# Performance work log

Measured on AMD Instinct MI355X. Metric: run time of the kernel, lower is better.

Reference implementation:

```python
"""Hybrid chunk-causal streaming-encoder layer with Hymba-style parallel head groups.

Per layer i:
  x += 1/2 * SwiGLU(RMSNorm(x))                                  (macaron half-FFN #1)
  h = RMSNorm(x);  [u | q | k | v] = h @ w_in                    (one combined input projection)
  y_ssm = GLU(S5(u))                                             (diagonal complex SSM head group)
  y_sb  = StickBreakingAttention(QKNorm(q), QKNorm(k), v)        (stick-breaking head group)
  x += concat(RMSNorm(y_ssm), RMSNorm(y_sb)) @ w_out             (one output projection)
  x += 1/2 * SwiGLU(RMSNorm(x))                                  (macaron half-FFN #2)
  x += RMSNorm((p[i] @ w_ple_proj) * sigmoid(RMSNorm(x) @ w_ple_gate))   (per-layer embedding)
Inputs: x (BATCH, SEQ, D_MODEL) f32, p (DEPTH, BATCH, SEQ, PLE_DIM) f32, parameters stacked over DEPTH.
Output: (BATCH, SEQ, D_MODEL).
"""
import math
import jax
import jax.numpy as jnp
from jax import lax

D_MODEL = 2048
BATCH = 8
SEQ = 4096
DEPTH = 1

CHUNK = 64
PLE_DIM = 256
MIX_WIDTH = D_MODEL
SSM_WIDTH = MIX_WIDTH // 2
SSM_GROUP = 16
SSM_GROUPS = SSM_WIDTH // SSM_GROUP
SSM_STATE = 64
SB_WIDTH = MIX_WIDTH - SSM_WIDTH
SB_HEAD_DIM = 128
SB_HEADS = SB_WIDTH // SB_HEAD_DIM
Q_BLOCK = 128
D_FF = ((8 * D_MODEL // 3 + 255) // 256) * 256
EPS = 1e-6
DT_MIN = 1e-3
DT_MAX = 1e-1
LAMBDA_RE_MAX = -1e-4


def rms_norm(x, gain):
    xf = x.astype(jnp.float32)
    y = xf * lax.rsqrt(jnp.mean(xf * xf, axis=-1, keepdims=True) + EPS)
    return (y * gain.astype(jnp.float32)).astype(x.dtype)


def swiglu(h, w_gate, w_up, w_down):
    return (jax.nn.silu(h @ w_gate) * (h @ w_up)) @ w_down


def _ssm_combine(left, right):
    a_l, b_l = left
    a_r, b_r = right
    return a_l * a_r, a_r * b_l + b_r


def s5_mixer(u, lam_re, lam_im, b_re, b_im, c_re, c_im, log_dt, d_skip, w_glu, b_glu):
    """u: (B, L, SSM_WIDTH) -> (B, L, SSM_WIDTH). Groups of 16 channels share one 64-dim complex diagonal state."""
    bsz, seq, _ = u.shape
    f32 = jnp.float32
    lam = lax.complex(jnp.minimum(lam_re.astype(f32), LAMBDA_RE_MAX), lam_im.astype(f32))
    dt = jnp.exp(log_dt.astype(f32))[:, None]
    lam_bar = jnp.exp(lam * dt)
    b_bar = ((lam_bar - 1.0) / lam)[:, :, None] * lax.complex(b_re.astype(f32), b_im.astype(f32))
    c = lax.complex(c_re.astype(f32), c_im.astype(f32))
    d = d_skip.astype(f32).reshape(SSM_GROUPS, SSM_GROUP)
    n_chunks = seq // CHUNK
    u_c = u.astype(f32).reshape(bsz, n_chunks, CHUNK, SSM_GROUPS, SSM_GROUP).transpose(1, 0, 2, 3, 4)
    a_chunk = jnp.broadcast_to(lam_bar, (bsz, CHUNK, SSM_GROUPS, SSM_STATE))

    def step(state, u_k):
        bu = jnp.einsum("bcgh,gph->bcgp", u_k, b_bar)
        a_cum, s_in = lax.associative_scan(_ssm_combine, (a_chunk, bu), axis=1)
        s = s_in + a_cum * state[:, None]
        y = jnp.real(jnp.einsum("bcgp,ghp->bcgh", s, c)) + d * u_k
        return s[:, -1], y

    state0 = jnp.zeros((bsz, SSM_GROUPS, SSM_STATE), jnp.complex64)
    _, y = lax.scan(step, state0, u_c)
    y = y.transpose(1, 0, 2, 3, 4).reshape(bsz, seq, SSM_WIDTH)
    z = jax.nn.gelu(y)
    out = z * jax.nn.sigmoid(z @ w_glu.astype(f32) + b_glu.astype(f32))
    return out.astype(u.dtype)


def stick_breaking_attention(q, k, v):
    """q, k, v: (B, H, L, Dh) -> (B, H, L, Dh). Strictly causal stick-breaking weights, no softmax, no positions."""
    f32 = jnp.float32
    seq = q.shape[2]
    scale = SB_HEAD_DIM ** -0.5
    qf, kf, vf = q.astype(f32), k.astype(f32), v.astype(f32)
    outs = []
    for blk in range(seq // Q_BLOCK):
        q0 = blk * Q_BLOCK
        k_end = q0 + Q_BLOCK
        z = jnp.einsum("bhqd,bhkd->bhqk", qf[:, :, q0:k_end], kf[:, :, :k_end]) * scale
        q_pos = q0 + jnp.arange(Q_BLOCK)[:, None]
        k_pos = jnp.arange(k_end)[None, :]
        before = k_pos < q_pos
        log_keep = jnp.where(before, jax.nn.log_sigmoid(-z), 0.0)
        log_pass = lax.cumsum(log_keep, axis=3, reverse=True) - log_keep
        w = jnp.where(before, jnp.exp(jax.nn.log_sigmoid(z) + log_pass), 0.0)
        outs.append(jnp.einsum("bhqk,bhkd->bhqd", w, vf[:, :, :k_end]))
    return jnp.concatenate(outs, axis=2).astype(q.dtype)


def setup_inputs(seed: int = 0) -> dict:
    key = jax.random.key(seed)
    ks = iter(jax.random.split(key, 40))
    D, F = D_MODEL, D_FF
    G, H, P = SSM_GROUPS, SSM_GROUP, SSM_STATE

    def nrm(shape, scale):
        return scale * jax.random.normal(next(ks), shape, jnp.float32)

    def gain(n):
        return 1.0 + nrm((DEPTH, n), 0.02)

    n_idx = jnp.arange(P, dtype=jnp.float32)
    return {
        "x": nrm((BATCH, SEQ, D), 1.0),
        "p": nrm((DEPTH, BATCH, SEQ, PLE_DIM), 1.0),
        "ffn1_norm": gain(D),
        "ffn1_w_gate": nrm((DEPTH, D, F), D ** -0.5),
        "ffn1_w_up": nrm((DEPTH, D, F), D ** -0.5),
        "ffn1_w_down": nrm((DEPTH, F, D), F ** -0.5),
        "mix_norm": gain(D),
        "w_in": nrm((DEPTH, D, SSM_WIDTH + 3 * SB_WIDTH), D ** -0.5),
        "ssm_lambda_re": -0.5 + nrm((DEPTH, G, P), 0.01),
        "ssm_lambda_im": math.pi * jnp.broadcast_to(n_idx, (DEPTH, G, P)) + nrm((DEPTH, G, P), 0.01),
        "ssm_b_re": nrm((DEPTH, G, P, H), (2 * H) ** -0.5),
        "ssm_b_im": nrm((DEPTH, G, P, H), (2 * H) ** -0.5),
        "ssm_c_re": nrm((DEPTH, G, H, P), (2 * P) ** -0.5),
        "ssm_c_im": nrm((DEPTH, G, H, P), (2 * P) ** -0.5),
        "ssm_log_dt": jax.random.uniform(next(ks), (DEPTH, G), jnp.float32, math.log(DT_MIN), math.log(DT_MAX)),
        "ssm_d": nrm((DEPTH, SSM_WIDTH), 1.0),
        "ssm_w_glu": nrm((DEPTH, SSM_WIDTH, SSM_WIDTH), SSM_WIDTH ** -0.5),
        "ssm_b_glu": nrm((DEPTH, SSM_WIDTH), 0.01),
        "q_norm": gain(SB_HEAD_DIM),
        "k_norm": gain(SB_HEAD_DIM),
        "out_norm_ssm": gain(SSM_WIDTH),
        "out_norm_sb": gain(SB_WIDTH),
        "w_out": nrm((DEPTH, MIX_WIDTH, D), MIX_WIDTH ** -0.5),
        "ffn2_norm": gain(D),
        "ffn2_w_gate": nrm((DEPTH, D, F), D ** -0.5),
        "ffn2_w_up": nrm((DEPTH, D, F), D ** -0.5),
        "ffn2_w_down": nrm((DEPTH, F, D), F ** -0.5),
        "ple_norm": gain(D),
        "w_ple_gate": nrm((DEPTH, D, D), D ** -0.5),
        "w_ple_proj": nrm((DEPTH, PLE_DIM, D), PLE_DIM ** -0.5),
        "ple_post_norm": gain(D),
    }


def reference(x, p, ffn1_norm, ffn1_w_gate, ffn1_w_up, ffn1_w_down, mix_norm, w_in,
              ssm_lambda_re, ssm_lambda_im, ssm_b_re, ssm_b_im, ssm_c_re, ssm_c_im,
              ssm_log_dt, ssm_d, ssm_w_glu, ssm_b_glu, q_norm, k_norm,
              out_norm_ssm, out_norm_sb, w_out, ffn2_norm, ffn2_w_gate, ffn2_w_up,
              ffn2_w_down, ple_norm, w_ple_gate, w_ple_proj, ple_post_norm):
    bsz, seq, _ = x.shape
    for i in range(DEPTH):
        x = x + 0.5 * swiglu(rms_norm(x, ffn1_norm[i]), ffn1_w_gate[i], ffn1_w_up[i], ffn1_w_down[i])

        h = rms_norm(x, mix_norm[i])
        proj = h @ w_in[i]
        u = proj[..., :SSM_WIDTH]
        q = proj[..., SSM_WIDTH:SSM_WIDTH + SB_WIDTH].reshape(bsz, seq, SB_HEADS, SB_HEAD_DIM)
        k = proj[..., SSM_WIDTH + SB_WIDTH:SSM_WIDTH + 2 * SB_WIDTH].reshape(bsz, seq, SB_HEADS, SB_HEAD_DIM)
        v = proj[..., SSM_WIDTH + 2 * SB_WIDTH:].reshape(bsz, seq, SB_HEADS, SB_HEAD_DIM)

        y_ssm = s5_mixer(u, ssm_lambda_re[i], ssm_lambda_im[i], ssm_b_re[i], ssm_b_im[i],
                         ssm_c_re[i], ssm_c_im[i], ssm_log_dt[i], ssm_d[i], ssm_w_glu[i], ssm_b_glu[i])

        q = rms_norm(q, q_norm[i]).transpose(0, 2, 1, 3)
        k = rms_norm(k, k_norm[i]).transpose(0, 2, 1, 3)
        y_sb = stick_breaking_attention(q, k, v.transpose(0, 2, 1, 3))
        y_sb = y_sb.transpose(0, 2, 1, 3).reshape(bsz, seq, SB_WIDTH)

        mixed = jnp.concatenate([rms_norm(y_ssm, out_norm_ssm[i]), rms_norm(y_sb, out_norm_sb[i])], axis=-1)
        x = x + mixed @ w_out[i]

        x = x + 0.5 * swiglu(rms_norm(x, ffn2_norm[i]), ffn2_w_gate[i], ffn2_w_up[i], ffn2_w_down[i])

        gate = jax.nn.sigmoid(rms_norm(x, ple_norm[i]) @ w_ple_gate[i])
        e = (p[i] @ w_ple_proj[i]) * gate
        x = x + rms_norm(e, ple_post_norm[i])
    return x
```

## Files before the change

kernel.hip:

```cpp
#include <hip/hip_runtime.h>
#include <hip/hip_cooperative_groups.h>
#include <cstdio>
#include <cstdint>
namespace cg = cooperative_groups;
namespace pg8 {
#define PG8_LAS __attribute__((address_space(3)))
typedef unsigned short bf16_t;
typedef short bf16x8 __attribute__((ext_vector_type(8)));
typedef float f32x4 __attribute__((ext_vector_type(4)));
typedef unsigned u32x4 __attribute__((ext_vector_type(4)));
constexpr int BM = 256, BK = 64, HALF = 128, HTB = HALF * BK * 2  , STAGE_BYTES = 8 * HTB, NXCD = 8, WGM = 8;

__host__ __device__ __forceinline__ int lds_byte(int r, int c) { const int st = (r >> 4) * 2 + (c >> 5), rr = r & 15, cc = c & 31, ob = rr * 64 + cc * 2; return st * 1024 + (ob ^ (((ob >> 9) & 1) << 5)); }
__host__ __device__ __forceinline__ void stage_rc(int b, int& R, int& C) { const int st = b / 1024, sb = b % 1024, swz = sb ^ (((sb >> 9) & 1) << 5); R = (st >> 1) * 16 + swz / 64; C = (st & 1) * 32 + (swz % 64) / 2; }
__host__ __device__ __forceinline__ int perm32(int rho) { const int n = rho >> 4, i = rho & 15; return 8 * (i >> 2) + 4 * n + (i & 3); }

struct Unit { int pm, pn, kh; };
struct Gemm { const bf16_t* A; const bf16_t* Bt; int M, N, K, KU; };

struct StaticOrder {
    int nM, nN, nwg, G, c;
    __host__ __device__ void init(int M, int N, int G_, int c_) { nM = M / BM; nN = N / BM; nwg = nM * nN; G = G_; c = c_; }
    __host__ __device__ bool next(int i, Unit& u) const {
        const long L = (long)i * G + c; if (L >= nwg) return false;
        int wgid = (int)L; { const int q = nwg / NXCD, r = nwg % NXCD, xcd = wgid % NXCD, off = wgid / NXCD; wgid = (xcd < r ? xcd * (q + 1) : r * (q + 1) + (xcd - r) * q) + off; }
        const int nig = WGM * nN, gid = wgid / nig, fm = gid * WGM, gsz = (nM - fm) < WGM ? (nM - fm) : WGM;
        u.pm = fm + ((wgid % nig) % gsz); u.pn = (wgid % nig) / gsz; u.kh = 0; return true;
    }
    __device__ __forceinline__ void a_ready(const Unit&) const {}
    __device__ __forceinline__ void done(const Unit&) const {}
};

__device__ __forceinline__ unsigned cvt_pk_bf16(float lo, float hi) { unsigned r; asm volatile("v_cvt_pk_bf16_f32 %0, %1, %2" : "=v"(r) : "v"(lo), "v"(hi)); return r; }
struct SplitOrder {
    StaticOrder base;
    __device__ bool next(int i, Unit& u) const { const bool r = base.next(i >> 1, u); u.kh = i & 1; return r; }
    __device__ __forceinline__ void a_ready(const Unit&) const {}
    __device__ __forceinline__ void done(const Unit&) const {}
};
typedef float f32x2 __attribute__((ext_vector_type(2)));
__device__ __forceinline__ float rstd_of(float ss, float inv_n) { return __builtin_amdgcn_rsqf(ss * inv_n + 1e-6f); }
__device__ __forceinline__ float sigmoid_f(float v) { return __builtin_amdgcn_rcpf(1.0f + __builtin_amdgcn_exp2f(-1.4426950408889634f * v)); }
__device__ __forceinline__ float bf_lo(unsigned w) { return __uint_as_float(w << 16); }
__device__ __forceinline__ float bf_hi(unsigned w) { return __uint_as_float(w & 0xffff0000u); }
__device__ __forceinline__ u32x4 pack8(const f32x4 a, const f32x4 b) { u32x4 w; w.x = cvt_pk_bf16(a[0], a[1]); w.y = cvt_pk_bf16(a[2], a[3]); w.z = cvt_pk_bf16(b[0], b[1]); w.w = cvt_pk_bf16(b[2], b[3]); return w; }
__device__ __forceinline__ float sumsq4(const f32x4 a) { return (a[0] * a[0] + a[1] * a[1]) + (a[2] * a[2] + a[3] * a[3]); }

struct EpiSwiGLU {
    static constexpr bool PERM = true, AFTER_DRAIN = false, MID = false;
    bf16_t* O; const float* ss; int ldo;
    __device__ __forceinline__ void operator()(f32x4 (&acc)[2][2][4][2], const Unit& u, int wr, int wc, int fr, int fq) const {
        const int row0 = u.pm * BM + wr * 64 + fr, col0 = u.pn * HALF + wc * 32 + 8 * fq;
#pragma unroll
        for (int ai = 0; ai < 2; ++ai)
#pragma unroll
            for (int m = 0; m < 4; ++m) {
                const int row = row0 + ai * HALF + m * 16; const float r = rstd_of(ss[row], 1.0f / 2048.0f);
                f32x4 o[2];
#pragma unroll
                for (int n = 0; n < 2; ++n) { const f32x4 g = acc[ai][0][m][n] * r, uu = acc[ai][1][m][n] * r;
#pragma unroll
                    for (int e = 0; e < 4; ++e) o[n][e] = g[e] * uu[e] * sigmoid_f(g[e]); }
                *(u32x4*)(O + (size_t)row * ldo + col0) = pack8(o[0], o[1]);
            }
    }
    __device__ __forceinline__ void mid(f32x4 (&)[2][2][4][2], const Unit&, int, int) const {}
};

template <int MODE, bool XF32> struct EpiResid {
    static constexpr bool PERM = true, AFTER_DRAIN = false, MID = (MODE == 1);
    const float* xin; bf16_t* xb; float* ssout; const float* ssa; const float* ssb;
    __device__ __forceinline__ void mid(f32x4 (&acc)[2][2][4][2], const Unit& u, int wr, int fr) const {
        {
            const int row0 = u.pm * BM + wr * 64 + fr;
#pragma unroll
            for (int ai = 0; ai < 2; ++ai)
#pragma unroll
                for (int m = 0; m < 4; ++m) { const int row = row0 + ai * HALF + m * 16;
                    const float ra = rstd_of(ssa[row], 1.0f / 1024.0f), rb = rstd_of(ssb[row], 1.0f / 1024.0f), ratio = ra * __builtin_amdgcn_rcpf(rb);
#pragma unroll
                    for (int bj = 0; bj < 2; ++bj)
#pragma unroll
                        for (int n = 0; n < 2; ++n) acc[ai][bj][m][n] = acc[ai][bj][m][n] * ratio;
                    asm volatile("" ::: "memory"); }
        }
    }
    __device__ __forceinline__ void operator()(f32x4 (&acc)[2][2][4][2], const Unit& u, int wr, int wc, int fr, int fq) const {
        if (MODE == 1 && u.kh == 0) { mid(acc, u, wr, fr); return; }
        const int row0 = u.pm * BM + wr * 64 + fr, col0 = u.pn * BM + wc * 32 + 8 * fq;
#pragma unroll
        for (int ai = 0; ai < 2; ++ai)
#pragma unroll
            for (int m = 0; m < 4; ++m) {
                const int row = row0 + ai * HALF + m * 16; const size_t off = (size_t)row * 2048 + col0;
                float sc = 0.5f; if constexpr (MODE == 1) sc = rstd_of(ssb[row], 1.0f / 1024.0f);
                float q = 0.f;
#pragma unroll
                for (int bj = 0; bj < 2; ++bj) {
                    f32x4 x0, x1;
                    if constexpr (XF32) { x0 = *(const f32x4*)(xin + off + bj * HALF); x1 = *(const f32x4*)(xin + off + bj * HALF + 4); }
                    else { const u32x4 xw = *(const u32x4*)(xb + off + bj * HALF); x0 = (f32x4){bf_lo(xw.x), bf_hi(xw.x), bf_lo(xw.y), bf_hi(xw.y)}; x1 = (f32x4){bf_lo(xw.z), bf_hi(xw.z), bf_lo(xw.w), bf_hi(xw.w)}; }
                    const f32x4 v0 = x0 + acc[ai][bj][m][0] * sc, v1 = x1 + acc[ai][bj][m][1] * sc;
                    *(u32x4*)(xb + off + bj * HALF) = pack8(v0, v1);
                    q += sumsq4(v0) + sumsq4(v1);
                }
                q += __shfl_xor(q, 16); q += __shfl_xor(q, 32);
                if (fq == 0 && ssout) atomicAdd(ssout + row, q);
                asm volatile("" ::: "memory");
            }
    }
};

struct EpiWin {
    static constexpr bool PERM = true, AFTER_DRAIN = false, MID = false;
    const float* ss; bf16_t *UG, *Q, *K, *V; const float *gq, *gk; PG8_LAS float* xch;
    __device__ __forceinline__ void mid(f32x4 (&)[2][2][4][2], const Unit&, int, int) const {}
    __device__ __forceinline__ void operator()(f32x4 (&acc)[2][2][4][2], const Unit& u, int wr, int wc, int fr, int fq) const {
        const int row0 = u.pm * BM + wr * 64 + fr, seg = u.pn >> 2, lc0 = (u.pn & 3) * BM + wc * 32 + 8 * fq; const float* ssr = ss + row0;
        if (seg == 0) {
#pragma unroll
            for (int ai = 0; ai < 2; ++ai)
#pragma unroll
                for (int m = 0; m < 4; ++m) { const float r = rstd_of(ssr[ai * HALF + m * 16], 1.0f / 2048.0f); const int row = row0 + ai * HALF + m * 16, b = row >> 12, t = row & 4095;
#pragma unroll
                    for (int bj = 0; bj < 2; ++bj) { const int col = lc0 + bj * HALF, g = col >> 4, half = (col >> 3) & 1;
                        *(u32x4*)(UG + ((size_t)((b * 64 + g) * 4096 + t) * 16 + 8 * half)) = pack8(acc[ai][bj][m][0] * r, acc[ai][bj][m][1] * r); } }
        } else if (seg == 3) {
#pragma unroll
            for (int ai = 0; ai < 2; ++ai)
#pragma unroll
                for (int m = 0; m < 4; ++m) { const float r = rstd_of(ssr[ai * HALF + m * 16], 1.0f / 2048.0f); const int row = row0 + ai * HALF + m * 16;
#pragma unroll
                    for (int bj = 0; bj < 2; ++bj) *(u32x4*)(V + (size_t)row * 1024 + lc0 + bj * HALF) = pack8(acc[ai][bj][m][0] * r, acc[ai][bj][m][1] * r); }
        } else {
#pragma unroll
            for (int ai = 0; ai < 2; ++ai)
#pragma unroll
                for (int m = 0; m < 4; ++m) { const int rl = ai * HALF + wr * 64 + m * 16 + fr;
#pragma unroll
                    for (int bj = 0; bj < 2; ++bj) { float q = sumsq4(acc[ai][bj][m][0]) + sumsq4(acc[ai][bj][m][1]); q += __shfl_xor(q, 16); q += __shfl_xor(q, 32);
                        if (fq == 0) xch[rl * 8 + bj * 4 + wc] = q; } }
            asm volatile("s_waitcnt lgkmcnt(0)" ::: "memory"); __builtin_amdgcn_s_barrier(); asm volatile("" ::: "memory");
            const float* gain = (seg == 1) ? gq : gk; bf16_t* dst = (seg == 1) ? Q : K;
            const float osc = (seg == 1) ? (0.08838834764831845f * 1.4426950408889634f) : 1.0f;
            const int d0 = wc * 32 + 8 * fq;
            const f32x4 g0 = *(const f32x4*)(gain + d0) * osc, g1 = *(const f32x4*)(gain + d0 + 4) * osc;
#pragma unroll
            for (int ai = 0; ai < 2; ++ai)
#pragma unroll
                for (int m = 0; m < 4; ++m) { const int rl = ai * HALF + wr * 64 + m * 16 + fr, row = u.pm * BM + rl;
                    const float epr = 1e-6f * (ssr[ai * HALF + m * 16] * (1.0f / 2048.0f) + 1e-6f);
#pragma unroll
                    for (int bj = 0; bj < 2; ++bj) { const f32x4 p = *(const PG8_LAS f32x4*)(xch + rl * 8 + bj * 4);
                        const float rq = __builtin_amdgcn_rsqf(((p[0] + p[1]) + (p[2] + p[3])) * (1.0f / 128.0f) + epr);
                        *(u32x4*)(dst + (size_t)row * 1024 + lc0 + bj * HALF) = pack8(acc[ai][bj][m][0] * g0 * rq, acc[ai][bj][m][1] * g1 * rq); } }
        }
    }
};

struct EpiGlu {
    static constexpr bool PERM = true, AFTER_DRAIN = false, MID = false;
    const bf16_t* Z; const float* bias; bf16_t* Y; float* ssout;
    __device__ __forceinline__ void mid(f32x4 (&)[2][2][4][2], const Unit&, int, int) const {}
    __device__ __forceinline__ void operator()(f32x4 (&acc)[2][2][4][2], const Unit& u, int wr, int wc, int fr, int fq) const {
        const int row0 = u.pm * BM + wr * 64 + fr, col0 = u.pn * BM + wc * 32 + 8 * fq;
        f32x4 bv[2][2];
#pragma unroll
        for (int bj = 0; bj < 2; ++bj)
#pragma unroll
            for (int n = 0; n < 2; ++n) bv[bj][n] = *(const f32x4*)(bias + col0 + bj * HALF + 4 * n);
#pragma unroll
        for (int ai = 0; ai < 2; ++ai)
#pragma unroll
            for (int m = 0; m < 4; ++m) { const int row = row0 + ai * HALF + m * 16; float q = 0.f;
#pragma unroll
                for (int bj = 0; bj < 2; ++bj) { const u32x4 zb = *(const u32x4*)(Z + (size_t)row * 1024 + col0 + bj * HALF);
                    const f32x4 z0 = {bf_lo(zb.x), bf_hi(zb.x), bf_lo(zb.y), bf_hi(zb.y)}, z1 = {bf_lo(zb.z), bf_hi(zb.z), bf_lo(zb.w), bf_hi(zb.w)};
                    const f32x4 a0 = acc[ai][bj][m][0] + bv[bj][0], a1 = acc[ai][bj][m][1] + bv[bj][1]; f32x4 y0, y1;
#pragma unroll
                    for (int e = 0; e < 4; ++e) { y0[e] = z0[e] * sigmoid_f(a0[e]); y1[e] = z1[e] * sigmoid_f(a1[e]); }
                    *(u32x4*)(Y + (size_t)row * 2048 + col0 + bj * HALF) = pack8(y0, y1); q += sumsq4(y0) + sumsq4(y1); }
                q += __shfl_xor(q, 16); q += __shfl_xor(q, 32);
                if (fq == 0) atomicAdd(ssout + row, q);
                asm volatile("" ::: "memory"); }
    }
};

struct EpiPle {
    static constexpr bool PERM = true, AFTER_DRAIN = false, MID = false;
    const bf16_t* PP; const float* ss; bf16_t* E; float* ssout;
    __device__ __forceinline__ void mid(f32x4 (&)[2][2][4][2], const Unit&, int, int) const {}
    __device__ __forceinline__ void operator()(f32x4 (&acc)[2][2][4][2], const Unit& u, int wr, int wc, int fr, int fq) const {
        const int row0 = u.pm * BM + wr * 64 + fr, col0 = u.pn * BM + wc * 32 + 8 * fq;
#pragma unroll
        for (int ai = 0; ai < 2; ++ai)
#pragma unroll
            for (int m = 0; m < 4; ++m) { const int row = row0 + ai * HALF + m * 16; const float r = rstd_of(ss[row], 1.0f / 2048.0f); float q = 0.f;
#pragma unroll
                for (int bj = 0; bj < 2; ++bj) { const u32x4 pb = *(const u32x4*)(PP + (size_t)row * 2048 + col0 + bj * HALF);
                    const f32x4 p0 = {bf_lo(pb.x), bf_hi(pb.x), bf_lo(pb.y), bf_hi(pb.y)}, p1 = {bf_lo(pb.z), bf_hi(pb.z), bf_lo(pb.w), bf_hi(pb.w)};
                    const f32x4 a0 = acc[ai][bj][m][0] * r, a1 = acc[ai][bj][m][1] * r; f32x4 y0, y1;
#pragma unroll
                    for (int e = 0; e < 4; ++e) { y0[e] = p0[e] * sigmoid_f(a0[e]); y1[e] = p1[e] * sigmoid_f(a1[e]); }
                    *(u32x4*)(E + (size_t)row * 2048 + col0 + bj * HALF) = pack8(y0, y1); q += sumsq4(y0) + sumsq4(y1); }
                q += __shfl_xor(q, 16); q += __shfl_xor(q, 32);
                if (fq == 0) atomicAdd(ssout + row, q);
                asm volatile("" ::: "memory"); }
    }
};

struct EpiPlain {
    static constexpr bool PERM = true, AFTER_DRAIN = false, MID = false;
    bf16_t* O; int ldo;
    __device__ __forceinline__ void mid(f32x4 (&)[2][2][4][2], const Unit&, int, int) const {}
    __device__ __forceinline__ void operator()(f32x4 (&acc)[2][2][4][2], const Unit& u, int wr, int wc, int fr, int fq) const {
        const int row0 = u.pm * BM + wr * 64 + fr, col0 = u.pn * BM + wc * 32 + 8 * fq;
#pragma unroll
        for (int ai = 0; ai < 2; ++ai)
#pragma unroll
            for (int m = 0; m < 4; ++m) { const int row = row0 + ai * HALF + m * 16;
#pragma unroll
                for (int bj = 0; bj < 2; ++bj) *(u32x4*)(O + (size_t)row * ldo + col0 + bj * HALF) = pack8(acc[ai][bj][m][0], acc[ai][bj][m][1]); }
    }
};
template <class Epi, class Sched, bool ALIGN_EPI = false, bool SP2 = false>
__device__ __forceinline__ void gemm_phase(PG8_LAS unsigned char* lds, const Gemm g, const Sched& S, const Epi& E, const int wave_s) {
    unsigned ones_ = ~0u; asm volatile("" : "+s"(ones_));
    const int lane = (int)__builtin_amdgcn_mbcnt_hi(ones_, __builtin_amdgcn_mbcnt_lo(ones_, 0u)), wid = wave_s, tid = wid * 64 + lane, wr = wid >> 2, wc = wid & 3, fr = lane & 15, fq = lane >> 4;
    const int K = g.K, nt = g.KU / BK;
    unsigned voffA[2], voffB[2];
#pragma unroll
    for (int i = 0; i < 2; ++i) { int R, C; stage_rc(tid * 16 + i * 8192, R, C); const int Rb = Epi::PERM ? ((R & ~31) + perm32(R & 31)) : R;
        voffA[i] = (unsigned)(R * K + C) * 2u; voffB[i] = (unsigned)(Rb * K + C) * 2u; }
    const size_t kstep = (size_t)(BK * 2);
    const size_t hstep = (size_t)HALF * K * 2;
    const size_t tstep = 2 * hstep;
    const unsigned ldsw = (unsigned)wid * 1024u;
    const int aoff = lds_byte(wr * 64 + fr, fq * 8), boff = lds_byte(wc * 32 + fr, fq * 8);
#define PG8_SA(b, h) (((b) * 2 + (h)) * HTB)
#define PG8_SB(b, h) ((4 + (b) * 2 + (h)) * HTB)
#define PG8_STAGE(bufoff, gbase, voff) do { _Pragma("unroll") for (int _i = 0; _i < 2; ++_i) \
        __builtin_amdgcn_global_load_lds((const unsigned*)((const char*)(gbase) + (voff)[_i]), (PG8_LAS unsigned*)(lds + (bufoff) + ldsw + _i * 8192), 16, 0, 0); } while (0)
#define PG8_LDA(dst, b, h) do { _Pragma("unroll") for (int m = 0; m < 4; ++m) _Pragma("unroll") for (int k = 0; k < 2; ++k) dst[m][k] = *(const PG8_LAS bf16x8*)(lds + PG8_SA(b, h) + aoff + m * 2048 + k * 1024); } while (0)
#define PG8_LDB(dst, b, h) do { _Pragma("unroll") for (int n = 0; n < 2; ++n) _Pragma("unroll") for (int k = 0; k < 2; ++k) dst[n][k] = *(const PG8_LAS bf16x8*)(lds + PG8_SB(b, h) + boff + n * 2048 + k * 1024); } while (0)
#define PG8_MMA(ai, bj, At, Bt) do { __builtin_amdgcn_s_setprio(1); _Pragma("unroll") for (int m = 0; m < 4; ++m) _Pragma("unroll") for (int n = 0; n < 2; ++n) _Pragma("unroll") for (int k = 0; k < 2; ++k) \
        acc[ai][bj][m][n] = __builtin_amdgcn_mfma_f32_16x16x32_bf16(Bt[n][k], At[m][k], acc[ai][bj][m][n], 0, 0, 0); __builtin_amdgcn_s_setprio(0); } while (0)
#define PG8_WAIT_V(n) asm volatile("s_waitcnt vmcnt(" #n ")" ::: "memory")
#define PG8_WAIT_L(n) asm volatile("s_waitcnt lgkmcnt(" #n ")" ::: "memory")
#define PG8_BAR __builtin_amdgcn_s_barrier()
#define PG8_SCHED __builtin_amdgcn_sched_barrier(0)
    Unit cur, nxt; int ui = 0;
    if (!S.next(0, cur)) return;
    f32x4 acc[2][2][4][2];
#pragma unroll
    for (int a = 0; a < 2; ++a)
#pragma unroll
        for (int b = 0; b < 2; ++b)
#pragma unroll
            for (int m = 0; m < 4; ++m)
#pragma unroll
                for (int n = 0; n < 2; ++n) acc[a][b][m][n] = (f32x4){0.f, 0.f, 0.f, 0.f};
    bf16x8 At[4][2], B0[2][2], B1[2][2];
    const size_t khb = (size_t)g.KU * 2; const char* cA = (const char*)g.A + (size_t)cur.pm * tstep + cur.kh * khb; const char* cB = (const char*)g.Bt + (size_t)cur.pn * tstep + cur.kh * khb;
    S.a_ready(cur);
    if constexpr (SP2) {
        PG8_STAGE(PG8_SB(0, 0), cB, voffB); PG8_STAGE(PG8_SB(0, 1), cB + hstep, voffB); PG8_STAGE(PG8_SA(0, 0), cA, voffA); PG8_STAGE(PG8_SA(0, 1), cA + hstep, voffA);
        if (wr == 1) PG8_BAR;
        PG8_WAIT_V(2); PG8_BAR;
        PG8_STAGE(PG8_SB(1, 0), cB + kstep, voffB); PG8_STAGE(PG8_SA(1, 0), cA + kstep, voffA); PG8_STAGE(PG8_SB(1, 1), cB + hstep + kstep, voffB);
        PG8_WAIT_V(6); PG8_BAR;
    } else {
        PG8_STAGE(PG8_SB(0, 0), cB, voffB); PG8_STAGE(PG8_SA(0, 0), cA, voffA); PG8_STAGE(PG8_SB(0, 1), cB + hstep, voffB); PG8_STAGE(PG8_SA(0, 1), cA + hstep, voffA);
        if (wr == 1) PG8_BAR;
        PG8_WAIT_V(4); PG8_BAR;
        PG8_STAGE(PG8_SB(1, 0), cB + kstep, voffB); PG8_STAGE(PG8_SA(1, 0), cA + kstep, voffA); PG8_STAGE(PG8_SB(1, 1), cB + hstep + kstep, voffB);
        PG8_WAIT_V(6); PG8_BAR;
    }
    for (;;) {
        const bool has_next = S.next(ui + 1, nxt);
        const char* nA = has_next ? (const char*)g.A + (size_t)nxt.pm * tstep + nxt.kh * khb : cA; const char* nB = has_next ? (const char*)g.Bt + (size_t)nxt.pn * tstep + nxt.kh * khb : cB;
        for (int t = 0; t < nt; t += 2) {
            const bool last = (t == nt - 2);
            const char* a1 = cA + (size_t)(t + 1) * kstep;
            const char* a2 = last ? nA : cA + (size_t)(t + 2) * kstep; const char* b2 = last ? nB : cB + (size_t)(t + 2) * kstep;
            const char* a3 = a2 + kstep; const char* b3 = b2 + kstep;
            if (last && has_next) S.a_ready(nxt);
            if constexpr (SP2) {
            PG8_LDB(B0, 0, 0); PG8_LDB(B1, 0, 1); PG8_SCHED; PG8_LDA(At, 0, 0); PG8_STAGE(PG8_SA(1, 1), a1 + hstep, voffA);
            PG8_WAIT_V(8); PG8_WAIT_L(0); PG8_BAR; PG8_MMA(0, 0, At, B0); PG8_MMA(0, 1, At, B1); PG8_BAR; PG8_SCHED;
            PG8_LDA(At, 0, 1); PG8_STAGE(PG8_SB(0, 0), b2, voffB); PG8_STAGE(PG8_SB(0, 1), b2 + hstep, voffB); PG8_STAGE(PG8_SA(0, 0), a2, voffA);
            PG8_WAIT_V(8); PG8_WAIT_L(0); PG8_BAR; PG8_MMA(1, 0, At, B0); PG8_MMA(1, 1, At, B1); PG8_BAR; PG8_SCHED;
            PG8_LDB(B0, 1, 0); PG8_LDB(B1, 1, 1); PG8_SCHED; PG8_LDA(At, 1, 0); PG8_STAGE(PG8_SA(0, 1), a2 + hstep, voffA);
            PG8_WAIT_V(8); PG8_WAIT_L(0); PG8_BAR; PG8_MMA(0, 0, At, B0); PG8_MMA(0, 1, At, B1); PG8_BAR; PG8_SCHED;
            PG8_LDA(At, 1, 1); PG8_STAGE(PG8_SB(1, 0), b3, voffB); PG8_STAGE(PG8_SB(1, 1), b3 + hstep, voffB); PG8_STAGE(PG8_SA(1, 0), a3, voffA);
            PG8_WAIT_V(8); PG8_WAIT_L(0); PG8_BAR; PG8_MMA(1, 0, At, B0); PG8_MMA(1, 1, At, B1); PG8_BAR; PG8_SCHED;
            } else {
            PG8_LDB(B0, 0, 0); PG8_SCHED; PG8_LDA(At, 0, 0); PG8_STAGE(PG8_SA(1, 1), a1 + hstep, voffA);
            PG8_WAIT_L(8); PG8_BAR; PG8_WAIT_L(0); PG8_MMA(0, 0, At, B0); PG8_BAR; PG8_SCHED;
            PG8_LDB(B1, 0, 1); PG8_STAGE(PG8_SB(0, 0), b2, voffB);
            PG8_BAR; PG8_WAIT_L(0); PG8_MMA(0, 1, At, B1); PG8_BAR;
            PG8_LDA(At, 0, 1); PG8_STAGE(PG8_SA(0, 0), a2, voffA);
            PG8_BAR; PG8_WAIT_L(0); PG8_MMA(1, 0, At, B0); PG8_BAR; PG8_SCHED;
            PG8_STAGE(PG8_SB(0, 1), b2 + hstep, voffB);
            PG8_WAIT_V(6); PG8_BAR; PG8_MMA(1, 1, At, B1); PG8_BAR;
            PG8_LDB(B0, 1, 0); PG8_SCHED; PG8_LDA(At, 1, 0); PG8_STAGE(PG8_SA(0, 1), a2 + hstep, voffA);
            PG8_WAIT_L(8); PG8_BAR; PG8_WAIT_L(0); PG8_MMA(0, 0, At, B0); PG8_BAR; PG8_SCHED;
            PG8_LDB(B1, 1, 1); PG8_STAGE(PG8_SB(1, 0), b3, voffB);
            PG8_BAR; PG8_WAIT_L(0); PG8_MMA(0, 1, At, B1); PG8_BAR;
            PG8_LDA(At, 1, 1); PG8_STAGE(PG8_SA(1, 0), a3, voffA);
            PG8_BAR; PG8_WAIT_L(0); PG8_MMA(1, 0, At, B0); PG8_BAR; PG8_SCHED;
            PG8_STAGE(PG8_SB(1, 1), b3 + hstep, voffB);
            PG8_WAIT_V(6); PG8_BAR; PG8_MMA(1, 1, At, B1); PG8_BAR;
            }
        }
        if constexpr (ALIGN_EPI) { if (wr == 0) PG8_BAR; }
        if constexpr (!Epi::AFTER_DRAIN) { E(acc, cur, wr, wc, fr, fq); S.done(cur); }
        if (!has_next) break;
        if (!(Epi::MID && cur.kh == 0))
#pragma unroll
        for (int a = 0; a < 2; ++a)
#pragma unroll
            for (int b = 0; b < 2; ++b)
#pragma unroll
                for (int m = 0; m < 4; ++m)
#pragma unroll
                    for (int n = 0; n < 2; ++n) acc[a][b][m][n] = (f32x4){0.f, 0.f, 0.f, 0.f};
        cur = nxt; cA = nA; cB = nB; ++ui;
        if constexpr (ALIGN_EPI) { if (wr == 1) PG8_BAR; }
    }
    PG8_WAIT_V(0);
    if constexpr (!ALIGN_EPI) { if (wr == 0) PG8_BAR; }
    PG8_BAR;
    if constexpr (Epi::AFTER_DRAIN) { E.fused(acc, cur, wr, wc, fr, fq, lds, wid, lane); S.done(cur); }
#undef PG8_SA
#undef PG8_SB
#undef PG8_STAGE
#undef PG8_LDA
#undef PG8_LDB
#undef PG8_MMA
#undef PG8_WAIT_V
#undef PG8_WAIT_L
#undef PG8_BAR
#undef PG8_SCHED
}
}
constexpr int NWAVES = 8, NTHREADS = 512;
constexpr int DM = 2048, NB = 8, SEQ = 4096, MROWS = NB * SEQ, FF = 5632, PLE = 256;
constexpr int SSMW = 1024, NG = 64, GH = 16, NP = 64, SBW = 1024, NHEAD = 8, HD = 128, NIN = 4096;
constexpr size_t MiB = 1u << 20;
constexpr size_t WS_STAT = 0;
constexpr size_t WS_LAM8 = 1 * MiB;
constexpr size_t WS_SSMMAT = 2 * MiB;
constexpr size_t WS_WGU1 = 8 * MiB, WS_WD1 = 52 * MiB, WS_WIN = 74 * MiB, WS_WGLU = 90 * MiB, WS_WOUT = 92 * MiB, WS_WGU2 = 100 * MiB, WS_WD2 = 144 * MiB, WS_WPG = 166 * MiB, WS_WPP = 174 * MiB;
constexpr size_t WS_PB = 176 * MiB;
constexpr size_t WS_XB = 192 * MiB;
constexpr size_t WS_YMIX = 320 * MiB;
constexpr size_t WS_ACT = 448 * MiB;
constexpr size_t WS_UG = WS_ACT, WS_Q = WS_ACT + 64 * MiB, WS_K = WS_ACT + 128 * MiB, WS_V = WS_ACT + 192 * MiB, WS_Z = WS_ACT + 256 * MiB, WS_E = WS_ACT;
constexpr size_t WS_END = 800 * MiB;
enum { ST_SS1 = 0, ST_SS2, ST_SSM, ST_SB, ST_SS3, ST_SS4, ST_SSE, ST_N };
constexpr int RING_BYTES = 131072, XCH_OFF = RING_BYTES, LDS_BYTES = 147456;

#define GAS __attribute__((address_space(1)))
#define LAS __attribute__((address_space(3)))
typedef unsigned short bf16;
typedef unsigned v4u __attribute__((ext_vector_type(4)));
typedef unsigned v2u __attribute__((ext_vector_type(2)));
typedef float f32x4 __attribute__((ext_vector_type(4)));
typedef short bf16x8 __attribute__((ext_vector_type(8)));
#define LDS_WAIT() asm volatile("s_waitcnt lgkmcnt(0)" ::: "memory")
using pg8::cvt_pk_bf16;
__device__ __forceinline__ float wave_sum(float v) {
#pragma unroll
    for (int o = 1; o < 64; o <<= 1) v += __shfl_xor(v, o);
    return v;
}
__device__ __forceinline__ f32x4 mfma16(bf16x8 a, bf16x8 b, f32x4 c) { return __builtin_amdgcn_mfma_f32_16x16x32_bf16(a, b, c, 0, 0, 0); }

#ifndef MK_DUP
#define MK_DUP 0u
#endif
constexpr int P0_REP = 1 + (int)(MK_DUP & 1u), P4_REP = 1 + (int)((MK_DUP >> 4) & 1u);
__device__ __forceinline__ void tr_item(const float* W, int K, int N, const float* gain, bf16* WT, int k0, int n0, int dstrow, LAS float* scr, int lane) {
    const int c4 = lane & 15, r0 = lane >> 4;
#pragma unroll 4
    for (int i = 0; i < 16; ++i) { const int kk = 4 * i + r0; f32x4 v = *(const GAS f32x4*)(W + (size_t)(k0 + kk) * N + n0 + 4 * c4); if (gain) v = v * gain[k0 + kk];
        *(LAS f32x4*)(scr + kk * 64 + 4 * (c4 ^ (2 * ((kk >> 3) & 7)))) = v; }
    LDS_WAIT(); asm volatile("" ::: "memory");
    const int c = lane & 7;
#pragma unroll
    for (int ps = 0; ps < 2; ++ps) { const int ng = (lane >> 3) + 8 * ps; f32x4 v[8];
#pragma unroll
        for (int j = 0; j < 8; ++j) v[j] = *(const LAS f32x4*)(scr + (8 * c + j) * 64 + 4 * (ng ^ (2 * c)));
#pragma unroll
        for (int i = 0; i < 4; ++i) { v4u o; o.x = cvt_pk_bf16(v[0][i], v[1][i]); o.y = cvt_pk_bf16(v[2][i], v[3][i]); o.z = cvt_pk_bf16(v[4][i], v[5][i]); o.w = cvt_pk_bf16(v[6][i], v[7][i]);
            *(GAS v4u*)(WT + (size_t)(dstrow + 4 * ng + i) * K + k0 + 8 * c) = o; } }
    LDS_WAIT(); asm volatile("" ::: "memory");
}

struct In {
    const float *x, *p, *ffn1_norm, *ffn1_wg, *ffn1_wu, *ffn1_wd, *mix_norm, *w_in, *lam_re, *lam_im, *b_re, *b_im, *c_re, *c_im, *log_dt, *ssm_d, *w_glu, *b_glu, *q_norm, *k_norm,
        *on_ssm, *on_sb, *w_out, *ffn2_norm, *ffn2_wg, *ffn2_wu, *ffn2_wd, *ple_norm, *w_pg, *w_pp, *ple_post;
};

__device__ __forceinline__ void ssm_build(const In& in, unsigned char* ws, LAS unsigned char* lds, int g, int tid) {
    LAS float* PW = (LAS float*)lds;
    LAS float* CO = PW + 9 * 64 * 2;
    LAS float* CB = CO + 64 * 2;
    LAS float* KT = CB + 64 * 16 * 2;
    if (tid < 64) {
        const int p = tid; const float dt = expf(in.log_dt[g]); const float lr = fminf(in.lam_re[g * 64 + p], -1e-4f), li = in.lam_im[g * 64 + p];
        const float a = lr * dt, th = li * dt; float s1, c1; sincosf(th, &s1, &c1); const float ea = expf(a);
        const float l1r = ea * c1, l1i = ea * s1;
        float pr = 1.f, pi = 0.f;
#pragma unroll
        for (int t = 0; t <= 8; ++t) { PW[(t * 64 + p) * 2] = pr; PW[(t * 64 + p) * 2 + 1] = pi; const float nr = pr * l1r - pi * l1i, ni = pr * l1i + pi * l1r; pr = nr; pi = ni; }
        float* l8 = (float*)(ws + WS_LAM8) + (g * 64 + p) * 2; l8[0] = PW[(8 * 64 + p) * 2]; l8[1] = PW[(8 * 64 + p) * 2 + 1];
        const float sh = sinf(0.5f * th); const float nr = expm1f(a) * c1 - 2.f * sh * sh, ni = l1i;
        const float den = 1.f / (lr * lr + li * li);
        CO[p * 2] = (nr * lr + ni * li) * den; CO[p * 2 + 1] = (ni * lr - nr * li) * den;
    }
    __syncthreads();
    for (int i = tid; i < 1024; i += NTHREADS) { const int p = i >> 4; const float br = in.b_re[g * 1024 + i], bi = in.b_im[g * 1024 + i], cr = CO[p * 2], ci = CO[p * 2 + 1];
        CB[i * 2] = cr * br - ci * bi; CB[i * 2 + 1] = cr * bi + ci * br; }
    __syncthreads();
    for (int i = tid; i < 2048; i += NTHREADS) { const int tau = i >> 8, h = (i >> 4) & 15, h2 = i & 15; float s = 0.f;
        for (int p = 0; p < 64; ++p) { const float cr = in.c_re[g * 1024 + h * 64 + p], ci = in.c_im[g * 1024 + h * 64 + p], pr = PW[(tau * 64 + p) * 2], pi = PW[(tau * 64 + p) * 2 + 1];
            const float wr = cr * pr - ci * pi, wi = cr * pi + ci * pr; s += wr * CB[(p * 16 + h2) * 2] - wi * CB[(p * 16 + h2) * 2 + 1]; }
        KT[i] = s; }
    __syncthreads();
    bf16* Ms = (bf16*)(ws + WS_SSMMAT) + (size_t)g * 3 * 16384; bf16* Mi = Ms + 16384; bf16* Mo = Mi + 16384;
    for (int i = tid; i < 16384; i += NTHREADS) { const int r = i >> 7, c = i & 127;
        { const int p = r & 63, s = c >> 4, h2 = c & 15; const float pr = PW[((7 - s) * 64 + p) * 2], pi = PW[((7 - s) * 64 + p) * 2 + 1], br = CB[(p * 16 + h2) * 2], bi = CB[(p * 16 + h2) * 2 + 1];
          const float v = (r < 64) ? (pr * br - pi * bi) : (pr * bi + pi * br); Ms[i] = (bf16)(cvt_pk_bf16(v, 0.f) & 0xffffu); }
        { const int t = r >> 4, h = r & 15, s = c >> 4, h2 = c & 15; float v = 0.f; if (s <= t) { v = KT[((t - s) * 16 + h) * 16 + h2]; if (r == c) v += in.ssm_d[g * 16 + h]; } Mi[i] = (bf16)(cvt_pk_bf16(v, 0.f) & 0xffffu); }
        { const int t = r >> 4, h = r & 15, p = c & 63; const float cr = in.c_re[g * 1024 + h * 64 + p], ci = in.c_im[g * 1024 + h * 64 + p], pr = PW[((t + 1) * 64 + p) * 2], pi = PW[((t + 1) * 64 + p) * 2 + 1];
          const float v = (c < 64) ? (cr * pr - ci * pi) : -(cr * pi + ci * pr); Mo[i] = (bf16)(cvt_pk_bf16(v, 0.f) & 0xffffu); }
    }
    __syncthreads();
}

__device__ __forceinline__ void p0_prologue(const In& in, float* out, unsigned char* ws, LAS unsigned char* lds, int tid, int lane, int wave) {
    const int G = gridDim.x, bx = blockIdx.x;
    for (int g = bx; g < NG; g += G) ssm_build(in, ws, lds, g, tid);
    { float* st = (float*)(ws + WS_STAT) + MROWS; for (int i = bx * NTHREADS + tid; i < (ST_N - 1) * MROWS; i += G * NTHREADS) st[i] = 0.f; }
    LAS float* scr = (LAS float*)(lds + wave * 16384);
    const int gw = bx * NWAVES + wave, NGW = G * NWAVES;
    constexpr int I_GU = (DM / 64) * (FF / 64), I_D = (FF / 64) * (DM / 64), I_IN = (DM / 64) * (NIN / 64), I_GLU = (SSMW / 64) * (SSMW / 64), I_SQ = (DM / 64) * (DM / 64), I_PP = (PLE / 64) * (DM / 64);
    constexpr int NITEMS = 4 * I_GU + 2 * I_D + I_IN + I_GLU + 2 * I_SQ + I_PP;
#define TR_ITEM(NI, Wp, Kd, Nd, gainp, dstoff, MODE) \
        if (r < (NI)) { const int nbk = (Nd) / 64, kb = r / nbk, nb = r % nbk, k0 = 64 * kb, n0 = 64 * nb; \
            const int dr = (MODE) == 0 ? n0 : (n0 / 128) * 256 + (n0 % 128) + ((MODE) == 2 ? 128 : 0); \
            tr_item((Wp), (Kd), (Nd), (gainp), (bf16*)(ws + (dstoff)), k0, n0, dr, scr, lane); continue; } r -= (NI);
    for (int it = gw; it < NITEMS * P0_REP; it += NGW) {
        int r = it % NITEMS;
        TR_ITEM(I_GU, in.ffn1_wg, DM, FF, in.ffn1_norm, WS_WGU1, 1)
        TR_ITEM(I_GU, in.ffn1_wu, DM, FF, in.ffn1_norm, WS_WGU1, 2)
        TR_ITEM(I_D, in.ffn1_wd, FF, DM, (const float*)nullptr, WS_WD1, 0)
        TR_ITEM(I_IN, in.w_in, DM, NIN, in.mix_norm, WS_WIN, 0)
        TR_ITEM(I_GLU, in.w_glu, SSMW, SSMW, (const float*)nullptr, WS_WGLU, 0)
        TR_ITEM(I_SQ, in.w_out, DM, DM, (k0 < 1024 ? in.on_ssm : in.on_sb - 1024), WS_WOUT, 0)
        TR_ITEM(I_GU, in.ffn2_wg, DM, FF, in.ffn2_norm, WS_WGU2, 1)
        TR_ITEM(I_GU, in.ffn2_wu, DM, FF, in.ffn2_norm, WS_WGU2, 2)
        TR_ITEM(I_D, in.ffn2_wd, FF, DM, (const float*)nullptr, WS_WD2, 0)
        TR_ITEM(I_SQ, in.w_pg, DM, DM, in.ple_norm, WS_WPG, 0)
        TR_ITEM(I_PP, in.w_pp, PLE, DM, (const float*)nullptr, WS_WPP, 0)
    }
#undef TR_ITEM
    { bf16* XB = (bf16*)(ws + WS_XB); float* ss1 = (float*)(ws + WS_STAT) + ST_SS1 * MROWS;
      for (int mm = gw; mm < MROWS * P0_REP; mm += NGW) { const int m = mm % MROWS; const GAS f32x4* xr = (const GAS f32x4*)(in.x + (size_t)m * DM) + lane; GAS v2u* o = (GAS v2u*)(XB + (size_t)m * DM) + lane; float s = 0.f;
#pragma unroll
          for (int j = 0; j < 8; ++j) { const f32x4 v = xr[64 * j]; s += (v.x * v.x + v.y * v.y) + (v.z * v.z + v.w * v.w); v2u w; w.x = cvt_pk_bf16(v.x, v.y); w.y = cvt_pk_bf16(v.z, v.w); o[64 * j] = w; }
          s = wave_sum(s); if (lane == 0) ss1[m] = s; } }
    { const GAS f32x4* ps = (const GAS f32x4*)in.p; GAS v2u* o = (GAS v2u*)(ws + WS_PB);
      for (int i = bx * NTHREADS + tid; i < MROWS * PLE / 4; i += G * NTHREADS) { const f32x4 v = ps[i]; v2u w; w.x = cvt_pk_bf16(v.x, v.y); w.y = cvt_pk_bf16(v.z, v.w); o[i] = w; } }
}

constexpr int SSM_DROW = 132, SSM_SROW = 136;
__device__ __forceinline__ void ssm_unit(unsigned char* ws, LAS unsigned char* lds, int b, int g, int lane, int wave) {
    const int r16 = lane & 15, q4 = lane >> 4;
    LAS float* DL = (LAS float*)lds; LAS bf16* S0 = (LAS bf16*)(lds + 64 * SSM_DROW * 4);
    const bf16* Ms = (const bf16*)(ws + WS_SSMMAT) + (size_t)g * 3 * 16384; const bf16* Mi = Ms + 16384; const bf16* Mo = Mi + 16384;
    bf16x8 aS[4], aI[4], aO[4];
#pragma unroll
    for (int ks = 0; ks < 4; ++ks) { const int o = (16 * wave + r16) * 128 + 32 * ks + 8 * q4; aS[ks] = *(const bf16x8*)(Ms + o); aI[ks] = *(const bf16x8*)(Mi + o); aO[ks] = *(const bf16x8*)(Mo + o); }
    const bf16* ug = (const bf16*)(ws + WS_UG) + (size_t)(b * 64 + g) * 4096 * 16;
    bf16* zb = (bf16*)(ws + WS_Z) + (size_t)b * 4096 * 1024 + g * 16;
    const float* l8 = (const float*)(ws + WS_LAM8) + (g * 64 + lane) * 2; const float l8r = l8[0], l8i = l8[1];
    float sre = 0.f, sim = 0.f;
    bf16x8 bu[4][4];
#define SSM_LOADU(SEG) do { _Pragma("unroll") for (int nt = 0; nt < 4; ++nt) { const int n = 64 * (SEG) + 16 * nt + r16; _Pragma("unroll") for (int ks = 0; ks < 4; ++ks) \
        bu[nt][ks] = *(const bf16x8*)(ug + (size_t)(n * 8 + 2 * ks + (q4 >> 1)) * 16 + 8 * (q4 & 1)); } } while (0)
    SSM_LOADU(0);
    for (int seg = 0; seg < 8; ++seg) {
        f32x4 ay[4];
#pragma unroll
        for (int nt = 0; nt < 4; ++nt) { f32x4 acc = {0.f, 0.f, 0.f, 0.f}, accy = {0.f, 0.f, 0.f, 0.f};
#pragma unroll
            for (int ks = 0; ks < 4; ++ks) { acc = mfma16(aS[ks], bu[nt][ks], acc); accy = mfma16(aI[ks], bu[nt][ks], accy); }
            *(LAS f32x4*)(DL + (16 * nt + r16) * SSM_DROW + 16 * wave + 4 * q4) = acc; ay[nt] = accy; }
        if (seg < 7) SSM_LOADU(seg + 1);
        __syncthreads();
        if (wave == 0) {
            for (int n = 0; n < 64; ++n) { S0[n * SSM_SROW + lane] = (bf16)(cvt_pk_bf16(sre, 0.f) & 0xffffu); S0[n * SSM_SROW + 64 + lane] = (bf16)(cvt_pk_bf16(sim, 0.f) & 0xffffu);
                const float dr = DL[n * SSM_DROW + lane], di = DL[n * SSM_DROW + 64 + lane];
                const float nr = l8r * sre - l8i * sim + dr, ni = l8r * sim + l8i * sre + di; sre = nr; sim = ni; }
        }
        __syncthreads();
#pragma unroll
        for (int nt = 0; nt < 4; ++nt) { const int n = 64 * seg + 16 * nt + r16; f32x4 acc = ay[nt];
#pragma unroll
            for (int ks = 0; ks < 4; ++ks) { const bf16x8 bs = *(const LAS bf16x8*)(S0 + (16 * nt + r16) * SSM_SROW + 32 * ks + 8 * q4); acc = mfma16(aO[ks], bs, acc); }
            f32x4 z;
#pragma unroll
            for (int e = 0; e < 4; ++e) { const float y = acc[e]; const float t = 1.5957691216057308f * (y + 0.044715f * y * y * y); z[e] = y * __builtin_amdgcn_rcpf(1.0f + __builtin_amdgcn_exp2f(-1.4426950408889634f * t)); }
            v2u w; w.x = cvt_pk_bf16(z[0], z[1]); w.y = cvt_pk_bf16(z[2], z[3]);
            *(v2u*)(zb + (size_t)(n * 8 + wave) * 1024 + 4 * q4) = w; }
    }
#undef SSM_LOADU
    __syncthreads();
}

constexpr int AT_KROW = 136, AT_VROW = 152, AT_SROW = 68, AT_PROW = 72;
constexpr int AT_KB = 64 * AT_KROW * 2, AT_VB = 64 * AT_VROW * 2, AT_BUF = AT_KB + AT_VB;
constexpr int AT_S_OFF = 2 * AT_BUF, AT_P_OFF = AT_S_OFF + 8 * 16 * AT_SROW * 4, AT_FLAG_OFF = AT_P_OFF + 8 * 16 * AT_PROW * 2;
static_assert(AT_FLAG_OFF + 64 <= RING_BYTES, "attention LDS");
constexpr float AT_THR = -152.0f;
typedef short s16x4 __attribute__((ext_vector_type(4)));
__device__ __forceinline__ s16x4 lds_tr(const LAS bf16* p) { return __builtin_bit_cast(s16x4, __builtin_amdgcn_ds_read_tr16_b64_v4i16((LAS s16x4*)p)); }
__device__ __forceinline__ void attn_unit(unsigned char* ws, LAS unsigned char* lds, int b, int h, int qb, int tid, int lane, int wave, bool do_ss) {
    const int r16 = lane & 15, q4 = lane >> 4;
    LAS float* Sw = (LAS float*)(lds + AT_S_OFF) + wave * 16 * AT_SROW; LAS bf16* Pw = (LAS bf16*)(lds + AT_P_OFF) + wave * 16 * AT_PROW;
    volatile LAS unsigned* flag = (volatile LAS unsigned*)(lds + AT_FLAG_OFF);
    const bf16* Qg = (const bf16*)(ws + WS_Q) + (size_t)b * SEQ * 1024 + h * 128;
    const bf16* Kg = (const bf16*)(ws + WS_K) + (size_t)b * SEQ * 1024 + h * 128;
    const bf16* Vg = (const bf16*)(ws + WS_V) + (size_t)b * SEQ * 1024 + h * 128;
    const int qw0 = 128 * qb + 16 * wave, qrow = qw0 + r16;
    bf16x8 qf[4];
#pragma unroll
    for (int ks = 0; ks < 4; ++ks) qf[ks] = *(const bf16x8*)(Qg + (size_t)qrow * 1024 + 32 * ks + 8 * q4);
    f32x4 o[8];
#pragma unroll
    for (int i = 0; i < 8; ++i) o[i] = (f32x4){0.f, 0.f, 0.f, 0.f};
    float carry = 0.f; bool done = false;
    const int pr0 = tid >> 4, pc = tid & 15;
    v4u kr[2], vr[2];
    int kt = 2 * qb + 1, buf = 0, it = 0;
#define AT_LOAD(KT) do { _Pragma("unroll") for (int i = 0; i < 2; ++i) { const size_t go = (size_t)(64 * (KT) + pr0 + 32 * i) * 1024 + 8 * pc; kr[i] = *(const v4u*)(Kg + go); vr[i] = *(const v4u*)(Vg + go); } } while (0)
#define AT_STAGE(B) do { _Pragma("unroll") for (int i = 0; i < 2; ++i) { const int row = pr0 + 32 * i; *(LAS v4u*)((LAS bf16*)(lds + (B) * AT_BUF) + row * AT_KROW + 8 * pc) = kr[i]; \
        *(LAS v4u*)((LAS bf16*)(lds + (B) * AT_BUF + AT_KB) + row * AT_VROW + 8 * pc) = vr[i]; } } while (0)
    AT_LOAD(kt); AT_STAGE(0);
    if (kt > 0) AT_LOAD(kt - 1);
    __syncthreads();
    for (;;) {
        const LAS bf16* Ks = (const LAS bf16*)(lds + buf * AT_BUF); const LAS bf16* Vs = (const LAS bf16*)(lds + buf * AT_BUF + AT_KB);
        const int j0 = 64 * kt;
        if (!done && j0 < qw0 + 15) {
#pragma unroll
            for (int t4 = 0; t4 < 4; ++t4) { f32x4 acc = {0.f, 0.f, 0.f, 0.f};
#pragma unroll
                for (int ks = 0; ks < 4; ++ks) { const bf16x8 ak = *(const LAS bf16x8*)(Ks + (16 * t4 + r16) * AT_KROW + 32 * ks + 8 * q4); acc = mfma16(ak, qf[ks], acc); }
                *(LAS f32x4*)(Sw + r16 * AT_SROW + 16 * t4 + 4 * q4) = acc; }
            LDS_WAIT(); __builtin_amdgcn_wave_barrier();
            float lk[16], ls[16];
#pragma unroll
            for (int c = 0; c < 4; ++c) { const f32x4 sv = *(const LAS f32x4*)(Sw + r16 * AT_SROW + 16 * q4 + 4 * c);
#pragma unroll
                for (int e = 0; e < 4; ++e) { const float z2 = sv[e]; const float az = __builtin_fabsf(z2); const float ex = __builtin_amdgcn_exp2f(-az); const float sp = fmaxf(z2, 0.f) + __builtin_amdgcn_logf(1.0f + ex);
                    const bool valid = (j0 + 16 * q4 + 4 * c + e) < qrow; lk[4 * c + e] = valid ? -sp : 0.f; ls[4 * c + e] = valid ? (z2 - sp) : -1.0e30f; } }
            float run = 0.f, ps[16];
#pragma unroll
            for (int i = 15; i >= 0; --i) { ps[i] = run; run += lk[i]; }
            const float t0 = __shfl(run, r16), t1 = __shfl(run, r16 + 16), t2 = __shfl(run, r16 + 32), t3 = __shfl(run, r16 + 48);
            const float offs = (q4 < 1 ? t1 : 0.f) + (q4 < 2 ? t2 : 0.f) + (q4 < 3 ? t3 : 0.f);
            const float base = carry + offs;
            float wv[16];
#pragma unroll
            for (int i = 0; i < 16; ++i) wv[i] = __builtin_amdgcn_exp2f(ls[i] + ps[i] + base);
            carry += (t0 + t1) + (t2 + t3);
            v4u p0, p1;
            p0.x = cvt_pk_bf16(wv[0], wv[1]); p0.y = cvt_pk_bf16(wv[2], wv[3]); p0.z = cvt_pk_bf16(wv[4], wv[5]); p0.w = cvt_pk_bf16(wv[6], wv[7]);
            p1.x = cvt_pk_bf16(wv[8], wv[9]); p1.y = cvt_pk_bf16(wv[10], wv[11]); p1.z = cvt_pk_bf16(wv[12], wv[13]); p1.w = cvt_pk_bf16(wv[14], wv[15]);
            *(LAS v4u*)(Pw + r16 * AT_PROW + 16 * q4) = p0; *(LAS v4u*)(Pw + r16 * AT_PROW + 16 * q4 + 8) = p1;
            LDS_WAIT(); __builtin_amdgcn_wave_barrier();
            bf16x8 bp[2];
#pragma unroll
            for (int ks = 0; ks < 2; ++ks) bp[ks] = *(const LAS bf16x8*)(Pw + r16 * AT_PROW + 32 * ks + 8 * q4);
            const LAS bf16* vb = Vs + (8 * q4 + (r16 >> 2)) * AT_VROW + 4 * (r16 & 3);
#pragma unroll
            for (int dt = 0; dt < 8; ++dt)
#pragma unroll
                for (int ks = 0; ks < 2; ++ks) { const s16x4 lo = lds_tr(vb + 32 * ks * AT_VROW + 16 * dt), hi = lds_tr(vb + (32 * ks + 4) * AT_VROW + 16 * dt);
                    const bf16x8 av = __builtin_shufflevector(lo, hi, 0, 1, 2, 3, 4, 5, 6, 7); o[dt] = mfma16(av, bp[ks], o[dt]); }
            done = __all(carry < AT_THR);
        }
        if (kt > 0) { AT_STAGE(buf ^ 1); if (kt > 1) AT_LOAD(kt - 2); }
        if (lane == 0) flag[(it & 1) * 8 + wave] = (!done && kt > 0) ? 1u : 0u;
        __syncthreads();
        unsigned any = 0;
#pragma unroll
        for (int i = 0; i < 8; ++i) any |= flag[(it & 1) * 8 + i];
        if (!any) break;
        --kt; buf ^= 1; ++it;
    }
#undef AT_LOAD
#undef AT_STAGE
    bf16* Y = (bf16*)(ws + WS_YMIX) + (size_t)(b * SEQ + qrow) * 2048 + 1024 + h * 128 + 4 * q4;
    float q = 0.f;
#pragma unroll
    for (int dt = 0; dt < 8; ++dt) { v2u w; w.x = cvt_pk_bf16(o[dt][0], o[dt][1]); w.y = cvt_pk_bf16(o[dt][2], o[dt][3]); *(v2u*)(Y + 16 * dt) = w; q += (o[dt][0] * o[dt][0] + o[dt][1] * o[dt][1]) + (o[dt][2] * o[dt][2] + o[dt][3] * o[dt][3]); }
    q += __shfl_xor(q, 16); q += __shfl_xor(q, 32);
    if (q4 == 0 && do_ss) atomicAdd((float*)(ws + WS_STAT) + ST_SB * MROWS + b * SEQ + qrow, q);
    __syncthreads();
}

struct Args { const float* in[31]; float* out; unsigned char* ws; };
#ifndef MK_PHASE_MASK
#define MK_PHASE_MASK 0xFFFFFFFFu
#endif
__global__ void __launch_bounds__(NTHREADS, 2) mk_fwd(Args args) {
    extern __shared__ __attribute__((aligned(16))) unsigned char lds_raw[];
    LAS unsigned char* lds = (LAS unsigned char*)lds_raw;
    cg::grid_group grid = cg::this_grid();
    const int wave_s = __builtin_amdgcn_readfirstlane(threadIdx.x >> 6);
#define FRESH_IDS unsigned ones_ = ~0u; asm volatile("" : "+s"(ones_)); const int lane = (int)__builtin_amdgcn_mbcnt_hi(ones_, __builtin_amdgcn_mbcnt_lo(ones_, 0u)), wave = wave_s, tid = wave * 64 + lane; (void)tid; (void)lane; (void)wave;
    const int G = gridDim.x, bx = blockIdx.x;
    unsigned char* ws = args.ws; float* out = args.out;
    In in;
    in.x = args.in[0]; in.p = args.in[1]; in.ffn1_norm = args.in[2]; in.ffn1_wg = args.in[3]; in.ffn1_wu = args.in[4]; in.ffn1_wd = args.in[5]; in.mix_norm = args.in[6]; in.w_in = args.in[7];
    in.lam_re = args.in[8]; in.lam_im = args.in[9]; in.b_re = args.in[10]; in.b_im = args.in[11]; in.c_re = args.in[12]; in.c_im = args.in[13]; in.log_dt = args.in[14]; in.ssm_d = args.in[15];
    in.w_glu = args.in[16]; in.b_glu = args.in[17]; in.q_norm = args.in[18]; in.k_norm = args.in[19]; in.on_ssm = args.in[20]; in.on_sb = args.in[21]; in.w_out = args.in[22];
    in.ffn2_norm = args.in[23]; in.ffn2_wg = args.in[24]; in.ffn2_wu = args.in[25]; in.ffn2_wd = args.in[26]; in.ple_norm = args.in[27]; in.w_pg = args.in[28]; in.w_pp = args.in[29]; in.ple_post = args.in[30];
    float* stat = (float*)(ws + WS_STAT);
    bf16* XB = (bf16*)(ws + WS_XB); bf16* ACT = (bf16*)(ws + WS_ACT); bf16* YMIX = (bf16*)(ws + WS_YMIX);
#define PH(k) ((MK_PHASE_MASK >> (k)) & 1u)
#ifndef MK_DUP
#define MK_DUP 0u
#endif
#define NREP(k) (1 + (int)((MK_DUP >> (k)) & 1u))

    { FRESH_IDS p0_prologue(in, out, ws, lds, tid, lane, wave); }
    grid.sync();
    for (int rep_ = 0; rep_ < NREP(1); ++rep_) { pg8::Gemm g{XB, (const bf16*)(ws + WS_WGU1), MROWS, 2 * FF, DM, DM}; pg8::StaticOrder S; S.init(MROWS, 2 * FF, G, bx);
        pg8::EpiSwiGLU E{ACT, stat + ST_SS1 * MROWS, FF}; pg8::gemm_phase<pg8::EpiSwiGLU, pg8::StaticOrder, true, true>(lds, g, S, E, wave_s); }
    grid.sync();
    for (int rep_ = 0; rep_ < NREP(2); ++rep_) { pg8::Gemm g{ACT, (const bf16*)(ws + WS_WD1), MROWS, DM, FF, FF}; pg8::StaticOrder S; S.init(MROWS, DM, G, bx);
        pg8::EpiResid<0, true> E{in.x, XB, (rep_ + 1 < NREP(2)) ? nullptr : stat + ST_SS2 * MROWS, nullptr, nullptr}; pg8::gemm_phase<pg8::EpiResid<0, true>, pg8::StaticOrder, true, true>(lds, g, S, E, wave_s); }
    grid.sync();
    for (int rep_ = 0; rep_ < NREP(3); ++rep_) { pg8::Gemm g{XB, (const bf16*)(ws + WS_WIN), MROWS, NIN, DM, DM}; pg8::StaticOrder S; S.init(MROWS, NIN, G, bx);
        pg8::EpiWin E{stat + ST_SS2 * MROWS, (bf16*)(ws + WS_UG), (bf16*)(ws + WS_Q), (bf16*)(ws + WS_K), (bf16*)(ws + WS_V), in.q_norm, in.k_norm, (LAS float*)(lds + XCH_OFF)};
        pg8::gemm_phase<pg8::EpiWin, pg8::StaticOrder, true, true>(lds, g, S, E, wave_s); }
    grid.sync();
    { FRESH_IDS
        for (int itt = bx; itt < (512 + 2048) * P4_REP; itt += G) { const int it = itt % (512 + 2048);
            if (it < 512) ssm_unit(ws, lds, it >> 6, it & 63, lane, wave);
            else { const int a = it - 512; attn_unit(ws, lds, a >> 8, (a >> 5) & 7, a & 31, tid, lane, wave, itt >= (512 + 2048) * (P4_REP - 1)); }
        }
    }
    grid.sync();
    if (PH(5)) { pg8::Gemm g{(const bf16*)(ws + WS_Z), (const bf16*)(ws + WS_WGLU), MROWS, SSMW, SSMW, SSMW}; pg8::StaticOrder S; S.init(MROWS, SSMW, G, bx);
        pg8::EpiGlu E{(const bf16*)(ws + WS_Z), in.b_glu, YMIX, stat + ST_SSM * MROWS}; pg8::gemm_phase<pg8::EpiGlu, pg8::StaticOrder, true, true>(lds, g, S, E, wave_s); }
    grid.sync();
    if (PH(6)) { pg8::Gemm g{YMIX, (const bf16*)(ws + WS_WOUT), MROWS, DM, DM, DM / 2}; pg8::SplitOrder S; S.base.init(MROWS, DM, G, bx);
        pg8::EpiResid<1, false> E{nullptr, XB, stat + ST_SS3 * MROWS, stat + ST_SSM * MROWS, stat + ST_SB * MROWS}; pg8::gemm_phase<pg8::EpiResid<1, false>, pg8::SplitOrder, true, true>(lds, g, S, E, wave_s); }
    grid.sync();
    if (PH(7)) { pg8::Gemm g{XB, (const bf16*)(ws + WS_WGU2), MROWS, 2 * FF, DM, DM}; pg8::StaticOrder S; S.init(MROWS, 2 * FF, G, bx);
        pg8::EpiSwiGLU E{ACT, stat + ST_SS3 * MROWS, FF}; pg8::gemm_phase<pg8::EpiSwiGLU, pg8::StaticOrder, true, true>(lds, g, S, E, wave_s); }
    grid.sync();
    if (PH(8)) { pg8::Gemm g{ACT, (const bf16*)(ws + WS_WD2), MROWS, DM, FF, FF}; pg8::StaticOrder S; S.init(MROWS, DM, G, bx);
        pg8::EpiResid<0, false> E{nullptr, XB, stat + ST_SS4 * MROWS, nullptr, nullptr}; pg8::gemm_phase<pg8::EpiResid<0, false>, pg8::StaticOrder, true, true>(lds, g, S, E, wave_s); }
    grid.sync();
    if (PH(9)) { pg8::Gemm g{(const bf16*)(ws + WS_PB), (const bf16*)(ws + WS_WPP), MROWS, DM, PLE, PLE}; pg8::StaticOrder S; S.init(MROWS, DM, G, bx);
        pg8::EpiPlain E{YMIX, DM}; pg8::gemm_phase<pg8::EpiPlain, pg8::StaticOrder, true, true>(lds, g, S, E, wave_s); }
    asm volatile("s_waitcnt vmcnt(0)" ::: "memory"); __syncthreads();
    if (PH(10)) { pg8::Gemm g{XB, (const bf16*)(ws + WS_WPG), MROWS, DM, DM, DM}; pg8::StaticOrder S; S.init(MROWS, DM, G, bx);
        pg8::EpiPle E{YMIX, stat + ST_SS4 * MROWS, (bf16*)(ws + WS_E), stat + ST_SSE * MROWS}; pg8::gemm_phase<pg8::EpiPle, pg8::StaticOrder, true, true>(lds, g, S, E, wave_s); }
    grid.sync();
    if (PH(11)) { FRESH_IDS const bf16* E = (const bf16*)(ws + WS_E); const float* sse = stat + ST_SSE * MROWS; const int gw = bx * NWAVES + wave, NGW = G * NWAVES;
        for (int m = gw; m < MROWS; m += NGW) { const float r = pg8::rstd_of(sse[m], 1.0f / 2048.0f); GAS f32x4* xr = (GAS f32x4*)(out + (size_t)m * DM) + lane; const GAS v2u* xbr = (const GAS v2u*)(XB + (size_t)m * DM) + lane; const GAS v2u* er = (const GAS v2u*)(E + (size_t)m * DM) + lane;
            const GAS f32x4* gp = (const GAS f32x4*)in.ple_post + lane;
#pragma unroll
            for (int j = 0; j < 8; ++j) { const v2u xw = xbr[64 * j]; const v2u w = er[64 * j]; const f32x4 gg = gp[64 * j]; f32x4 v;
                v.x = pg8::bf_lo(xw.x) + pg8::bf_lo(w.x) * r * gg.x; v.y = pg8::bf_hi(xw.x) + pg8::bf_hi(w.x) * r * gg.y; v.z = pg8::bf_lo(xw.y) + pg8::bf_lo(w.y) * r * gg.z; v.w = pg8::bf_hi(xw.y) + pg8::bf_hi(w.y) * r * gg.w; xr[64 * j] = v; } } }
#undef PH
}

extern "C" void kernel_launch(void* const* d_in, const int* in_sizes, int n_in, void* d_out, int out_size, void* d_ws, size_t ws_size, hipStream_t stream) {
    static int grid = 0;
    if (grid == 0) {
        if (n_in != 31 || out_size != MROWS * DM || ws_size < WS_END) { fprintf(stderr, "kernel_launch: unexpected shapes (n_in %d, out %d, ws %zu)\n", n_in, out_size, ws_size); grid = -1; return; }
        int dev = 0, cus = 0, per_cu = 0;
        hipGetDevice(&dev); hipDeviceGetAttribute(&cus, hipDeviceAttributeMultiprocessorCount, dev);
        if (hipFuncSetAttribute((const void*)mk_fwd, hipFuncAttributeMaxDynamicSharedMemorySize, LDS_BYTES) != hipSuccess) { fprintf(stderr, "kernel_launch: hipFuncSetAttribute failed\n"); grid = -1; return; }
        if (hipOccupancyMaxActiveBlocksPerMultiprocessor(&per_cu, (const void*)mk_fwd, NTHREADS, LDS_BYTES) != hipSuccess || per_cu < 1) { fprintf(stderr, "kernel_launch: occupancy query gives %d\n", per_cu); per_cu = 1; }
        (void)hipGetLastError();
        grid = cus * 1;
    }
    if (grid < 0) return;
    Args a{};
    for (int i = 0; i < 31; ++i) a.in[i] = (const float*)d_in[i];
    a.out = (float*)d_out; a.ws = (unsigned char*)d_ws;
    void* kargs[] = {&a};
    hipError_t e = hipLaunchCooperativeKernel((const void*)mk_fwd, dim3(grid), dim3(NTHREADS), kargs, LDS_BYTES, stream);
    if (e != hipSuccess) fprintf(stderr, "kernel_launch: cooperative launch failed: %s (grid %d)\n", hipGetErrorString(e), grid);
}
```

Baseline: 5.706 ms.

## Add hierarchical XCD barrier, blocked SwiGLU output layout, and epilogue load batching

Replaces cooperative grid.sync between phases with a two-level per-XCD atomic barrier. The SwiGLU epilogue now writes its activation in a K-blocked tile layout, consumed by the down-projection GEMM through a new ABLK addressing mode. Per-row norm statistics for SwiGLU are prefetched into LDS with global_load_lds. Residual, GLU and PLE epilogues issue all their global loads before computing, and the residual input for FFN1 now comes from bf16 XB instead of f32 x. The barrier adds spin and timeout logic that can misbehave, and the changes raise register pressure.

```diff
diff --git a/kernel.hip b/kernel.hip
--- a/kernel.hip
+++ b/kernel.hip
@@ -15,7 +15,7 @@
 __host__ __device__ __forceinline__ void stage_rc(int b, int& R, int& C) { const int st = b / 1024, sb = b % 1024, swz = sb ^ (((sb >> 9) & 1) << 5); R = (st >> 1) * 16 + swz / 64; C = (st & 1) * 32 + (swz % 64) / 2; }
 __host__ __device__ __forceinline__ int perm32(int rho) { const int n = rho >> 4, i = rho & 15; return 8 * (i >> 2) + 4 * n + (i & 3); }
 
-struct Unit { int pm, pn, kh; };
+struct Unit { int pm, pn, kh, par; };
 struct Gemm { const bf16_t* A; const bf16_t* Bt; int M, N, K, KU; };
 
 struct StaticOrder {
@@ -47,28 +47,31 @@
 __device__ __forceinline__ float sumsq4(const f32x4 a) { return (a[0] * a[0] + a[1] * a[1]) + (a[2] * a[2] + a[3] * a[3]); }
 
 struct EpiSwiGLU {
-    static constexpr bool PERM = true, AFTER_DRAIN = false, MID = false;
-    bf16_t* O; const float* ss; int ldo;
+    static constexpr bool PERM = true, AFTER_DRAIN = false, MID = false, PREF = true;
+    bf16_t* O; const float* ss; int ldo; PG8_LAS float* sl;
+    __device__ __forceinline__ void prefetch(const Unit& u, int wid, int lane) const {
+        if (wid < 4) __builtin_amdgcn_global_load_lds((const unsigned*)(ss + u.pm * BM + 64 * wid + lane), (PG8_LAS unsigned*)(sl + u.par * 256 + 64 * wid), 4, 0, 0);
+    }
     __device__ __forceinline__ void operator()(f32x4 (&acc)[2][2][4][2], const Unit& u, int wr, int wc, int fr, int fq) const {
         const int row0 = u.pm * BM + wr * 64 + fr, col0 = u.pn * HALF + wc * 32 + 8 * fq;
 #pragma unroll
         for (int ai = 0; ai < 2; ++ai)
 #pragma unroll
             for (int m = 0; m < 4; ++m) {
-                const int row = row0 + ai * HALF + m * 16; const float r = rstd_of(ss[row], 1.0f / 2048.0f);
+                const int row = row0 + ai * HALF + m * 16; const float r = rstd_of(sl[u.par * 256 + ai * HALF + wr * 64 + m * 16 + fr], 1.0f / 2048.0f);
                 f32x4 o[2];
 #pragma unroll
                 for (int n = 0; n < 2; ++n) { const f32x4 g = acc[ai][0][m][n] * r, uu = acc[ai][1][m][n] * r;
 #pragma unroll
                     for (int e = 0; e < 4; ++e) o[n][e] = g[e] * uu[e] * sigmoid_f(g[e]); }
-                *(u32x4*)(O + (size_t)row * ldo + col0) = pack8(o[0], o[1]);
+                *(u32x4*)(O + (((size_t)u.pm * (ldo / 64) + (col0 >> 6)) * BM + (ai * HALF + wr * 64 + m * 16 + fr)) * 64 + (col0 & 63)) = pack8(o[0], o[1]);
             }
     }
     __device__ __forceinline__ void mid(f32x4 (&)[2][2][4][2], const Unit&, int, int) const {}
 };
 
 template <int MODE, bool XF32> struct EpiResid {
-    static constexpr bool PERM = true, AFTER_DRAIN = false, MID = (MODE == 1);
+    static constexpr bool PERM = true, AFTER_DRAIN = false, MID = (MODE == 1), PREF = false;
     const float* xin; bf16_t* xb; float* ssout; const float* ssa; const float* ssb;
     __device__ __forceinline__ void mid(f32x4 (&acc)[2][2][4][2], const Unit& u, int wr, int fr) const {
         {
@@ -88,6 +91,15 @@
     __device__ __forceinline__ void operator()(f32x4 (&acc)[2][2][4][2], const Unit& u, int wr, int wc, int fr, int fq) const {
         if (MODE == 1 && u.kh == 0) { mid(acc, u, wr, fr); return; }
         const int row0 = u.pm * BM + wr * 64 + fr, col0 = u.pn * BM + wc * 32 + 8 * fq;
+        u32x4 xw[2][4][2]; f32x4 xf[XF32 ? 16 : 1][2];
+#pragma unroll
+        for (int ai = 0; ai < 2; ++ai)
+#pragma unroll
+            for (int m = 0; m < 4; ++m)
+#pragma unroll
+                for (int bj = 0; bj < 2; ++bj) { const size_t off = (size_t)(row0 + ai * HALF + m * 16) * 2048 + col0 + bj * HALF;
+                    if constexpr (XF32) { xf[(ai * 4 + m) * 2 + bj][0] = *(const f32x4*)(xin + off); xf[(ai * 4 + m) * 2 + bj][1] = *(const f32x4*)(xin + off + 4); }
+                    else xw[ai][m][bj] = *(const u32x4*)(xb + off); }
 #pragma unroll
         for (int ai = 0; ai < 2; ++ai)
 #pragma unroll
@@ -98,21 +110,20 @@
 #pragma unroll
                 for (int bj = 0; bj < 2; ++bj) {
                     f32x4 x0, x1;
-                    if constexpr (XF32) { x0 = *(const f32x4*)(xin + off + bj * HALF); x1 = *(const f32x4*)(xin + off + bj * HALF + 4); }
-                    else { const u32x4 xw = *(const u32x4*)(xb + off + bj * HALF); x0 = (f32x4){bf_lo(xw.x), bf_hi(xw.x), bf_lo(xw.y), bf_hi(xw.y)}; x1 = (f32x4){bf_lo(xw.z), bf_hi(xw.z), bf_lo(xw.w), bf_hi(xw.w)}; }
+                    if constexpr (XF32) { x0 = xf[(ai * 4 + m) * 2 + bj][0]; x1 = xf[(ai * 4 + m) * 2 + bj][1]; }
+                    else { const u32x4 w = xw[ai][m][bj]; x0 = (f32x4){bf_lo(w.x), bf_hi(w.x), bf_lo(w.y), bf_hi(w.y)}; x1 = (f32x4){bf_lo(w.z), bf_hi(w.z), bf_lo(w.w), bf_hi(w.w)}; }
                     const f32x4 v0 = x0 + acc[ai][bj][m][0] * sc, v1 = x1 + acc[ai][bj][m][1] * sc;
                     *(u32x4*)(xb + off + bj * HALF) = pack8(v0, v1);
                     q += sumsq4(v0) + sumsq4(v1);
                 }
                 q += __shfl_xor(q, 16); q += __shfl_xor(q, 32);
                 if (fq == 0 && ssout) atomicAdd(ssout + row, q);
-                asm volatile("" ::: "memory");
             }
     }
 };
 
 struct EpiWin {
-    static constexpr bool PERM = true, AFTER_DRAIN = false, MID = false;
+    static constexpr bool PERM = true, AFTER_DRAIN = false, MID = false, PREF = false;
     const float* ss; bf16_t *UG, *Q, *K, *V; const float *gq, *gk; PG8_LAS float* xch;
     __device__ __forceinline__ void mid(f32x4 (&)[2][2][4][2], const Unit&, int, int) const {}
     __device__ __forceinline__ void operator()(f32x4 (&acc)[2][2][4][2], const Unit& u, int wr, int wc, int fr, int fq) const {
@@ -159,7 +170,7 @@
 };
 
 struct EpiGlu {
-    static constexpr bool PERM = true, AFTER_DRAIN = false, MID = false;
+    static constexpr bool PERM = true, AFTER_DRAIN = false, MID = false, PREF = false;
     const bf16_t* Z; const float* bias; bf16_t* Y; float* ssout;
     __device__ __forceinline__ void mid(f32x4 (&)[2][2][4][2], const Unit&, int, int) const {}
     __device__ __forceinline__ void operator()(f32x4 (&acc)[2][2][4][2], const Unit& u, int wr, int wc, int fr, int fq) const {
@@ -169,48 +180,60 @@
         for (int bj = 0; bj < 2; ++bj)
 #pragma unroll
             for (int n = 0; n < 2; ++n) bv[bj][n] = *(const f32x4*)(bias + col0 + bj * HALF + 4 * n);
+        u32x4 zw[2][4][2];
 #pragma unroll
         for (int ai = 0; ai < 2; ++ai)
 #pragma unroll
+            for (int m = 0; m < 4; ++m)
+#pragma unroll
+                for (int bj = 0; bj < 2; ++bj) zw[ai][m][bj] = *(const u32x4*)(Z + (size_t)(row0 + ai * HALF + m * 16) * 1024 + col0 + bj * HALF);
+#pragma unroll
+        for (int ai = 0; ai < 2; ++ai)
+#pragma unroll
             for (int m = 0; m < 4; ++m) { const int row = row0 + ai * HALF + m * 16; float q = 0.f;
 #pragma unroll
-                for (int bj = 0; bj < 2; ++bj) { const u32x4 zb = *(const u32x4*)(Z + (size_t)row * 1024 + col0 + bj * HALF);
+                for (int bj = 0; bj < 2; ++bj) { const u32x4 zb = zw[ai][m][bj];
                     const f32x4 z0 = {bf_lo(zb.x), bf_hi(zb.x), bf_lo(zb.y), bf_hi(zb.y)}, z1 = {bf_lo(zb.z), bf_hi(zb.z), bf_lo(zb.w), bf_hi(zb.w)};
                     const f32x4 a0 = acc[ai][bj][m][0] + bv[bj][0], a1 = acc[ai][bj][m][1] + bv[bj][1]; f32x4 y0, y1;
 #pragma unroll
                     for (int e = 0; e < 4; ++e) { y0[e] = z0[e] * sigmoid_f(a0[e]); y1[e] = z1[e] * sigmoid_f(a1[e]); }
                     *(u32x4*)(Y + (size_t)row * 2048 + col0 + bj * HALF) = pack8(y0, y1); q += sumsq4(y0) + sumsq4(y1); }
                 q += __shfl_xor(q, 16); q += __shfl_xor(q, 32);
-                if (fq == 0) atomicAdd(ssout + row, q);
-                asm volatile("" ::: "memory"); }
+                if (fq == 0) atomicAdd(ssout + row, q); }
     }
 };
 
 struct EpiPle {
-    static constexpr bool PERM = true, AFTER_DRAIN = false, MID = false;
+    static constexpr bool PERM = true, AFTER_DRAIN = false, MID = false, PREF = false;
     const bf16_t* PP; const float* ss; bf16_t* E; float* ssout;
     __device__ __forceinline__ void mid(f32x4 (&)[2][2][4][2], const Unit&, int, int) const {}
     __device__ __forceinline__ void operator()(f32x4 (&acc)[2][2][4][2], const Unit& u, int wr, int wc, int fr, int fq) const {
         const int row0 = u.pm * BM + wr * 64 + fr, col0 = u.pn * BM + wc * 32 + 8 * fq;
+        u32x4 pw[2][4][2];
 #pragma unroll
         for (int ai = 0; ai < 2; ++ai)
 #pragma unroll
+            for (int m = 0; m < 4; ++m)
+#pragma unroll
+                for (int bj = 0; bj < 2; ++bj) pw[ai][m][bj] = *(const u32x4*)(PP + (size_t)(row0 + ai * HALF + m * 16) * 2048 + col0 + bj * HALF);
+#pragma unroll
+        for (int ai = 0; ai < 2; ++ai)
+#pragma unroll
             for (int m = 0; m < 4; ++m) { const int row = row0 + ai * HALF + m * 16; const float r = rstd_of(ss[row], 1.0f / 2048.0f); float q = 0.f;
 #pragma unroll
-                for (int bj = 0; bj < 2; ++bj) { const u32x4 pb = *(const u32x4*)(PP + (size_t)row * 2048 + col0 + bj * HALF);
+                for (int bj = 0; bj < 2; ++bj) { const u32x4 pb = pw[ai][m][bj];
                     const f32x4 p0 = {bf_lo(pb.x), bf_hi(pb.x), bf_lo(pb.y), bf_hi(pb.y)}, p1 = {bf_lo(pb.z), bf_hi(pb.z), bf_lo(pb.w), bf_hi(pb.w)};
                     const f32x4 a0 = acc[ai][bj][m][0] * r, a1 = acc[ai][bj][m][1] * r; f32x4 y0, y1;
 #pragma unroll
                     for (int e = 0; e < 4; ++e) { y0[e] = p0[e] * sigmoid_f(a0[e]); y1[e] = p1[e] * sigmoid_f(a1[e]); }
                     *(u32x4*)(E + (size_t)row * 2048 + col0 + bj * HALF) = pack8(y0, y1); q += sumsq4(y0) + sumsq4(y1); }
                 q += __shfl_xor(q, 16); q += __shfl_xor(q, 32);
-                if (fq == 0) atomicAdd(ssout + row, q);
-                asm volatile("" ::: "memory"); }
+                if (fq == 0) atomicAdd(ssout + row, q); }
     }
 };
 
 struct EpiPlain {
-    static constexpr bool PERM = true, AFTER_DRAIN = false, MID = false;
+    static constexpr bool PERM = true, AFTER_DRAIN = false, MID = false, PREF = false;
     bf16_t* O; int ldo;
     __device__ __forceinline__ void mid(f32x4 (&)[2][2][4][2], const Unit&, int, int) const {}
     __device__ __forceinline__ void operator()(f32x4 (&acc)[2][2][4][2], const Unit& u, int wr, int wc, int fr, int fq) const {
@@ -223,7 +246,7 @@
                 for (int bj = 0; bj < 2; ++bj) *(u32x4*)(O + (size_t)row * ldo + col0 + bj * HALF) = pack8(acc[ai][bj][m][0], acc[ai][bj][m][1]); }
     }
 };
-template <class Epi, class Sched, bool ALIGN_EPI = false, bool SP2 = false>
+template <class Epi, class Sched, bool ALIGN_EPI = false, bool SP2 = false, bool ABLK = false>
 __device__ __forceinline__ void gemm_phase(PG8_LAS unsigned char* lds, const Gemm g, const Sched& S, const Epi& E, const int wave_s) {
     unsigned ones_ = ~0u; asm volatile("" : "+s"(ones_));
     const int lane = (int)__builtin_amdgcn_mbcnt_hi(ones_, __builtin_amdgcn_mbcnt_lo(ones_, 0u)), wid = wave_s, tid = wid * 64 + lane, wr = wid >> 2, wc = wid & 3, fr = lane & 15, fq = lane >> 4;
@@ -231,10 +254,11 @@
     unsigned voffA[2], voffB[2];
 #pragma unroll
     for (int i = 0; i < 2; ++i) { int R, C; stage_rc(tid * 16 + i * 8192, R, C); const int Rb = Epi::PERM ? ((R & ~31) + perm32(R & 31)) : R;
-        voffA[i] = (unsigned)(R * K + C) * 2u; voffB[i] = (unsigned)(Rb * K + C) * 2u; }
+        voffA[i] = ABLK ? (unsigned)(R * BK + C) * 2u : (unsigned)(R * K + C) * 2u; voffB[i] = (unsigned)(Rb * K + C) * 2u; }
     const size_t kstep = (size_t)(BK * 2);
     const size_t hstep = (size_t)HALF * K * 2;
     const size_t tstep = 2 * hstep;
+    const size_t kstepA = ABLK ? (size_t)(BM * BK * 2) : kstep, hstepA = ABLK ? (size_t)(HALF * BK * 2) : hstep;
     const unsigned ldsw = (unsigned)wid * 1024u;
     const int aoff = lds_byte(wr * 64 + fr, fq * 8), boff = lds_byte(wc * 32 + fr, fq * 8);
 #define PG8_SA(b, h) (((b) * 2 + (h)) * HTB)
@@ -251,6 +275,8 @@
 #define PG8_SCHED __builtin_amdgcn_sched_barrier(0)
     Unit cur, nxt; int ui = 0;
     if (!S.next(0, cur)) return;
+    cur.par = 0;
+    if constexpr (Epi::PREF) E.prefetch(cur, wid, lane);
     f32x4 acc[2][2][4][2];
 #pragma unroll
     for (int a = 0; a < 2; ++a)
@@ -261,41 +287,41 @@
 #pragma unroll
                 for (int n = 0; n < 2; ++n) acc[a][b][m][n] = (f32x4){0.f, 0.f, 0.f, 0.f};
     bf16x8 At[4][2], B0[2][2], B1[2][2];
-    const size_t khb = (size_t)g.KU * 2; const char* cA = (const char*)g.A + (size_t)cur.pm * tstep + cur.kh * khb; const char* cB = (const char*)g.Bt + (size_t)cur.pn * tstep + cur.kh * khb;
+    const size_t khb = (size_t)g.KU * 2, khbA = ABLK ? (size_t)(g.KU / BK) * kstepA : khb; const char* cA = (const char*)g.A + (size_t)cur.pm * tstep + cur.kh * khbA; const char* cB = (const char*)g.Bt + (size_t)cur.pn * tstep + cur.kh * khb;
     S.a_ready(cur);
     if constexpr (SP2) {
-        PG8_STAGE(PG8_SB(0, 0), cB, voffB); PG8_STAGE(PG8_SB(0, 1), cB + hstep, voffB); PG8_STAGE(PG8_SA(0, 0), cA, voffA); PG8_STAGE(PG8_SA(0, 1), cA + hstep, voffA);
+        PG8_STAGE(PG8_SB(0, 0), cB, voffB); PG8_STAGE(PG8_SB(0, 1), cB + hstep, voffB); PG8_STAGE(PG8_SA(0, 0), cA, voffA); PG8_STAGE(PG8_SA(0, 1), cA + hstepA, voffA);
         if (wr == 1) PG8_BAR;
         PG8_WAIT_V(2); PG8_BAR;
-        PG8_STAGE(PG8_SB(1, 0), cB + kstep, voffB); PG8_STAGE(PG8_SA(1, 0), cA + kstep, voffA); PG8_STAGE(PG8_SB(1, 1), cB + hstep + kstep, voffB);
+        PG8_STAGE(PG8_SB(1, 0), cB + kstep, voffB); PG8_STAGE(PG8_SA(1, 0), cA + kstepA, voffA); PG8_STAGE(PG8_SB(1, 1), cB + hstep + kstep, voffB);
         PG8_WAIT_V(6); PG8_BAR;
     } else {
-        PG8_STAGE(PG8_SB(0, 0), cB, voffB); PG8_STAGE(PG8_SA(0, 0), cA, voffA); PG8_STAGE(PG8_SB(0, 1), cB + hstep, voffB); PG8_STAGE(PG8_SA(0, 1), cA + hstep, voffA);
+        PG8_STAGE(PG8_SB(0, 0), cB, voffB); PG8_STAGE(PG8_SA(0, 0), cA, voffA); PG8_STAGE(PG8_SB(0, 1), cB + hstep, voffB); PG8_STAGE(PG8_SA(0, 1), cA + hstepA, voffA);
         if (wr == 1) PG8_BAR;
         PG8_WAIT_V(4); PG8_BAR;
-        PG8_STAGE(PG8_SB(1, 0), cB + kstep, voffB); PG8_STAGE(PG8_SA(1, 0), cA + kstep, voffA); PG8_STAGE(PG8_SB(1, 1), cB + hstep + kstep, voffB);
+        PG8_STAGE(PG8_SB(1, 0), cB + kstep, voffB); PG8_STAGE(PG8_SA(1, 0), cA + kstepA, voffA); PG8_STAGE(PG8_SB(1, 1), cB + hstep + kstep, voffB);
         PG8_WAIT_V(6); PG8_BAR;
     }
     for (;;) {
-        const bool has_next = S.next(ui + 1, nxt);
-        const char* nA = has_next ? (const char*)g.A + (size_t)nxt.pm * tstep + nxt.kh * khb : cA; const char* nB = has_next ? (const char*)g.Bt + (size_t)nxt.pn * tstep + nxt.kh * khb : cB;
+        const bool has_next = S.next(ui + 1, nxt); nxt.par = (ui + 1) & 1;
+        const char* nA = has_next ? (const char*)g.A + (size_t)nxt.pm * tstep + nxt.kh * khbA : cA; const char* nB = has_next ? (const char*)g.Bt + (size_t)nxt.pn * tstep + nxt.kh * khb : cB;
         for (int t = 0; t < nt; t += 2) {
             const bool last = (t == nt - 2);
-            const char* a1 = cA + (size_t)(t + 1) * kstep;
-            const char* a2 = last ? nA : cA + (size_t)(t + 2) * kstep; const char* b2 = last ? nB : cB + (size_t)(t + 2) * kstep;
-            const char* a3 = a2 + kstep; const char* b3 = b2 + kstep;
-            if (last && has_next) S.a_ready(nxt);
+            const char* a1 = cA + (size_t)(t + 1) * kstepA;
+            const char* a2 = last ? nA : cA + (size_t)(t + 2) * kstepA; const char* b2 = last ? nB : cB + (size_t)(t + 2) * kstep;
+            const char* a3 = a2 + kstepA; const char* b3 = b2 + kstep;
+            if (last && has_next) { S.a_ready(nxt); if constexpr (Epi::PREF) E.prefetch(nxt, wid, lane); }
             if constexpr (SP2) {
-            PG8_LDB(B0, 0, 0); PG8_LDB(B1, 0, 1); PG8_SCHED; PG8_LDA(At, 0, 0); PG8_STAGE(PG8_SA(1, 1), a1 + hstep, voffA);
+            PG8_LDB(B0, 0, 0); PG8_LDB(B1, 0, 1); PG8_SCHED; PG8_LDA(At, 0, 0); PG8_STAGE(PG8_SA(1, 1), a1 + hstepA, voffA);
             PG8_WAIT_V(8); PG8_WAIT_L(0); PG8_BAR; PG8_MMA(0, 0, At, B0); PG8_MMA(0, 1, At, B1); PG8_BAR; PG8_SCHED;
             PG8_LDA(At, 0, 1); PG8_STAGE(PG8_SB(0, 0), b2, voffB); PG8_STAGE(PG8_SB(0, 1), b2 + hstep, voffB); PG8_STAGE(PG8_SA(0, 0), a2, voffA);
             PG8_WAIT_V(8); PG8_WAIT_L(0); PG8_BAR; PG8_MMA(1, 0, At, B0); PG8_MMA(1, 1, At, B1); PG8_BAR; PG8_SCHED;
-            PG8_LDB(B0, 1, 0); PG8_LDB(B1, 1, 1); PG8_SCHED; PG8_LDA(At, 1, 0); PG8_STAGE(PG8_SA(0, 1), a2 + hstep, voffA);
+            PG8_LDB(B0, 1, 0); PG8_LDB(B1, 1, 1); PG8_SCHED; PG8_LDA(At, 1, 0); PG8_STAGE(PG8_SA(0, 1), a2 + hstepA, voffA);
             PG8_WAIT_V(8); PG8_WAIT_L(0); PG8_BAR; PG8_MMA(0, 0, At, B0); PG8_MMA(0, 1, At, B1); PG8_BAR; PG8_SCHED;
             PG8_LDA(At, 1, 1); PG8_STAGE(PG8_SB(1, 0), b3, voffB); PG8_STAGE(PG8_SB(1, 1), b3 + hstep, voffB); PG8_STAGE(PG8_SA(1, 0), a3, voffA);
             PG8_WAIT_V(8); PG8_WAIT_L(0); PG8_BAR; PG8_MMA(1, 0, At, B0); PG8_MMA(1, 1, At, B1); PG8_BAR; PG8_SCHED;
             } else {
-            PG8_LDB(B0, 0, 0); PG8_SCHED; PG8_LDA(At, 0, 0); PG8_STAGE(PG8_SA(1, 1), a1 + hstep, voffA);
+            PG8_LDB(B0, 0, 0); PG8_SCHED; PG8_LDA(At, 0, 0); PG8_STAGE(PG8_SA(1, 1), a1 + hstepA, voffA);
             PG8_WAIT_L(8); PG8_BAR; PG8_WAIT_L(0); PG8_MMA(0, 0, At, B0); PG8_BAR; PG8_SCHED;
             PG8_LDB(B1, 0, 1); PG8_STAGE(PG8_SB(0, 0), b2, voffB);
             PG8_BAR; PG8_WAIT_L(0); PG8_MMA(0, 1, At, B1); PG8_BAR;
@@ -303,7 +329,7 @@
             PG8_BAR; PG8_WAIT_L(0); PG8_MMA(1, 0, At, B0); PG8_BAR; PG8_SCHED;
             PG8_STAGE(PG8_SB(0, 1), b2 + hstep, voffB);
             PG8_WAIT_V(6); PG8_BAR; PG8_MMA(1, 1, At, B1); PG8_BAR;
-            PG8_LDB(B0, 1, 0); PG8_SCHED; PG8_LDA(At, 1, 0); PG8_STAGE(PG8_SA(0, 1), a2 + hstep, voffA);
+            PG8_LDB(B0, 1, 0); PG8_SCHED; PG8_LDA(At, 1, 0); PG8_STAGE(PG8_SA(0, 1), a2 + hstepA, voffA);
             PG8_WAIT_L(8); PG8_BAR; PG8_WAIT_L(0); PG8_MMA(0, 0, At, B0); PG8_BAR; PG8_SCHED;
             PG8_LDB(B1, 1, 1); PG8_STAGE(PG8_SB(1, 0), b3, voffB);
             PG8_BAR; PG8_WAIT_L(0); PG8_MMA(0, 1, At, B1); PG8_BAR;
@@ -349,6 +375,8 @@
 constexpr int SSMW = 1024, NG = 64, GH = 16, NP = 64, SBW = 1024, NHEAD = 8, HD = 128, NIN = 4096;
 constexpr size_t MiB = 1u << 20;
 constexpr size_t WS_STAT = 0;
+constexpr size_t WS_BAR = 960 * 1024;
+constexpr int BAR_WORDS = 3456;
 constexpr size_t WS_LAM8 = 1 * MiB;
 constexpr size_t WS_SSMMAT = 2 * MiB;
 constexpr size_t WS_WGU1 = 8 * MiB, WS_WD1 = 52 * MiB, WS_WIN = 74 * MiB, WS_WGLU = 90 * MiB, WS_WOUT = 92 * MiB, WS_WGU2 = 100 * MiB, WS_WD2 = 144 * MiB, WS_WPG = 166 * MiB, WS_WPP = 174 * MiB;
@@ -408,6 +436,8 @@
     LAS float* CO = PW + 9 * 64 * 2;
     LAS float* CB = CO + 64 * 2;
     LAS float* KT = CB + 64 * 16 * 2;
+    LAS float* CR = KT + 2048; LAS float* CI = CR + 1024;
+    for (int i = tid; i < 1024; i += NTHREADS) { CR[i] = in.c_re[g * 1024 + i]; CI[i] = in.c_im[g * 1024 + i]; }
     if (tid < 64) {
         const int p = tid; const float dt = expf(in.log_dt[g]); const float lr = fminf(in.lam_re[g * 64 + p], -1e-4f), li = in.lam_im[g * 64 + p];
         const float a = lr * dt, th = li * dt; float s1, c1; sincosf(th, &s1, &c1); const float ea = expf(a);
@@ -425,7 +455,7 @@
         CB[i * 2] = cr * br - ci * bi; CB[i * 2 + 1] = cr * bi + ci * br; }
     __syncthreads();
     for (int i = tid; i < 2048; i += NTHREADS) { const int tau = i >> 8, h = (i >> 4) & 15, h2 = i & 15; float s = 0.f;
-        for (int p = 0; p < 64; ++p) { const float cr = in.c_re[g * 1024 + h * 64 + p], ci = in.c_im[g * 1024 + h * 64 + p], pr = PW[(tau * 64 + p) * 2], pi = PW[(tau * 64 + p) * 2 + 1];
+        for (int p = 0; p < 64; ++p) { const float cr = CR[h * 64 + p], ci = CI[h * 64 + p], pr = PW[(tau * 64 + p) * 2], pi = PW[(tau * 64 + p) * 2 + 1];
             const float wr = cr * pr - ci * pi, wi = cr * pi + ci * pr; s += wr * CB[(p * 16 + h2) * 2] - wi * CB[(p * 16 + h2) * 2 + 1]; }
         KT[i] = s; }
     __syncthreads();
@@ -434,7 +464,7 @@
         { const int p = r & 63, s = c >> 4, h2 = c & 15; const float pr = PW[((7 - s) * 64 + p) * 2], pi = PW[((7 - s) * 64 + p) * 2 + 1], br = CB[(p * 16 + h2) * 2], bi = CB[(p * 16 + h2) * 2 + 1];
           const float v = (r < 64) ? (pr * br - pi * bi) : (pr * bi + pi * br); Ms[i] = (bf16)(cvt_pk_bf16(v, 0.f) & 0xffffu); }
         { const int t = r >> 4, h = r & 15, s = c >> 4, h2 = c & 15; float v = 0.f; if (s <= t) { v = KT[((t - s) * 16 + h) * 16 + h2]; if (r == c) v += in.ssm_d[g * 16 + h]; } Mi[i] = (bf16)(cvt_pk_bf16(v, 0.f) & 0xffffu); }
-        { const int t = r >> 4, h = r & 15, p = c & 63; const float cr = in.c_re[g * 1024 + h * 64 + p], ci = in.c_im[g * 1024 + h * 64 + p], pr = PW[((t + 1) * 64 + p) * 2], pi = PW[((t + 1) * 64 + p) * 2 + 1];
+        { const int t = r >> 4, h = r & 15, p = c & 63; const float cr = CR[h * 64 + p], ci = CI[h * 64 + p], pr = PW[((t + 1) * 64 + p) * 2], pi = PW[((t + 1) * 64 + p) * 2 + 1];
           const float v = (c < 64) ? (cr * pr - ci * pi) : -(cr * pi + ci * pr); Mo[i] = (bf16)(cvt_pk_bf16(v, 0.f) & 0xffffu); }
     }
     __syncthreads();
@@ -442,6 +472,7 @@
 
 __device__ __forceinline__ void p0_prologue(const In& in, float* out, unsigned char* ws, LAS unsigned char* lds, int tid, int lane, int wave) {
     const int G = gridDim.x, bx = blockIdx.x;
+    if (bx == 0) { unsigned* bw = (unsigned*)(ws + WS_BAR); for (int i = tid; i < BAR_WORDS; i += NTHREADS) bw[i] = 0u; }
     for (int g = bx; g < NG; g += G) ssm_build(in, ws, lds, g, tid);
     { float* st = (float*)(ws + WS_STAT) + MROWS; for (int i = bx * NTHREADS + tid; i < (ST_N - 1) * MROWS; i += G * NTHREADS) st[i] = 0.f; }
     LAS float* scr = (LAS float*)(lds + wave * 16384);
@@ -614,6 +645,75 @@
     __syncthreads();
 }
 
+#define XB_TMO      128
+#define XB_XCNT(j)  (256  + 64 * (j))
+#define XB_XSUB(j)  (1280 + 64 * (j))
+#define XB_XGEN(j)  (2304 + 64 * (j))
+#define XB_TOP      3328
+#define XB_TOPGEN   3392
+#define XCD_BAR_WORDS 3456
+#define XB_SPIN_CAP (1u << 18)
+
+__device__ __forceinline__ unsigned xb_ld(unsigned* p)              { return __hip_atomic_load(p, __ATOMIC_RELAXED, __HIP_MEMORY_SCOPE_AGENT); }
+__device__ __forceinline__ unsigned xb_add(unsigned* p, unsigned v) { return __hip_atomic_fetch_add(p, v, __ATOMIC_RELAXED, __HIP_MEMORY_SCOPE_AGENT); }
+__device__ __forceinline__ unsigned xb_xcc_id() { return (unsigned)__builtin_amdgcn_s_getreg((3 << 11) | 20) & 0xFu; }
+#define XB_SPIN(cond, bar) do { unsigned _sp = 0; while (cond) { __builtin_amdgcn_s_sleep(1); \
+    if ((++_sp & 255u) == 0u) { if (xb_ld(&(bar)[XB_TMO])) break; if (_sp > XB_SPIN_CAP) { atomicAdd(&(bar)[XB_TMO], 1u); break; } } } } while (0)
+
+struct XcdBarrier {
+    unsigned* bar; unsigned x;
+    volatile LAS unsigned* st;
+};
+
+__device__ __forceinline__ XcdBarrier xcd_barrier_post(unsigned* bar, volatile LAS unsigned* st) {
+    XcdBarrier b; b.bar = bar; b.x = xb_xcc_id(); b.st = st;
+    if (threadIdx.x == 0) (void)xb_add(&bar[XB_XCNT(b.x)], 1u);
+    return b;
+}
+__device__ __forceinline__ void xcd_barrier_complete(unsigned* bar, unsigned x, unsigned& nloc, unsigned& nx) {
+    const unsigned G = gridDim.x * gridDim.y * gridDim.z;
+    unsigned sum, cnt, mine, sp = 0u;
+    for (;;) {
+        sum = 0u; cnt = 0u; mine = 0u;
+#pragma unroll
+        for (unsigned j = 0; j < 16; ++j) { const unsigned c = xb_ld(&bar[XB_XCNT(j)]); sum += c; cnt += (c > 0u) ? 1u : 0u; mine = (j == x) ? c : mine; }
+        if (sum == G) break;
+        __builtin_amdgcn_s_sleep(1);
+        if ((++sp & 255u) == 0u) { if (xb_ld(&bar[XB_TMO])) break; if (sp > XB_SPIN_CAP) { atomicAdd(&bar[XB_TMO], 1u); break; } }
+    }
+    nloc = mine > 0u ? mine : 1u; nx = cnt > 0u ? cnt : 1u;
+}
+
+__device__ __forceinline__ void xcd_barrier(const XcdBarrier& b) {
+    asm volatile("s_waitcnt vmcnt(0)" ::: "memory");
+    __syncthreads();
+    if (threadIdx.x == 0) {
+        unsigned* bar = b.bar;
+        __builtin_amdgcn_s_waitcnt(0);
+        unsigned nloc = b.st[0], nx = b.st[1];
+        if (nloc == 0u) { xcd_barrier_complete(bar, b.x, nloc, nx); b.st[0] = nloc; b.st[1] = nx; }
+        const unsigned old = xb_add(&bar[XB_XSUB(b.x)], 1u);
+        const unsigned gen = old / nloc;
+        if (old + 1u == (gen + 1u) * nloc) {
+            __builtin_amdgcn_fence(__ATOMIC_RELEASE, "agent");
+            asm volatile("s_waitcnt vmcnt(0)" ::: "memory");
+            const unsigned og = xb_add(&bar[XB_TOP], 1u);
+            const unsigned tg = og / nx;
+            if (og + 1u == (tg + 1u) * nx) xb_add(&bar[XB_TOPGEN], 1u);
+            else XB_SPIN(xb_ld(&bar[XB_TOPGEN]) == tg, bar);
+            __builtin_amdgcn_fence(__ATOMIC_ACQUIRE, "agent");
+            xb_add(&bar[XB_XGEN(b.x)], 1u);
+            asm volatile("s_waitcnt vmcnt(0)" ::: "memory");
+        } else {
+            XB_SPIN(xb_ld(&bar[XB_XGEN(b.x)]) == gen, bar);
+            __builtin_amdgcn_fence(__ATOMIC_ACQUIRE, "agent");
+            asm volatile("s_waitcnt vmcnt(0)" ::: "memory");
+        }
+    }
+    __syncthreads();
+}
+
+static_assert(BAR_WORDS == XCD_BAR_WORDS, "barrier words");
 struct Args { const float* in[31]; float* out; unsigned char* ws; };
 #ifndef MK_PHASE_MASK
 #define MK_PHASE_MASK 0xFFFFFFFFu
@@ -622,6 +722,9 @@
     extern __shared__ __attribute__((aligned(16))) unsigned char lds_raw[];
     LAS unsigned char* lds = (LAS unsigned char*)lds_raw;
     cg::grid_group grid = cg::this_grid();
+    volatile LAS unsigned* bar_st = (volatile LAS unsigned*)(lds + XCH_OFF + 12288);
+    if (threadIdx.x < 2) bar_st[threadIdx.x] = 0u;
+    __syncthreads();
     const int wave_s = __builtin_amdgcn_readfirstlane(threadIdx.x >> 6);
 #define FRESH_IDS unsigned ones_ = ~0u; asm volatile("" : "+s"(ones_)); const int lane = (int)__builtin_amdgcn_mbcnt_hi(ones_, __builtin_amdgcn_mbcnt_lo(ones_, 0u)), wave = wave_s, tid = wave * 64 + lane; (void)tid; (void)lane; (void)wave;
     const int G = gridDim.x, bx = blockIdx.x;
@@ -641,41 +744,42 @@
 
     { FRESH_IDS p0_prologue(in, out, ws, lds, tid, lane, wave); }
     grid.sync();
+    const XcdBarrier xbar = xcd_barrier_post((unsigned*)(ws + WS_BAR), bar_st);
     for (int rep_ = 0; rep_ < NREP(1); ++rep_) { pg8::Gemm g{XB, (const bf16*)(ws + WS_WGU1), MROWS, 2 * FF, DM, DM}; pg8::StaticOrder S; S.init(MROWS, 2 * FF, G, bx);
-        pg8::EpiSwiGLU E{ACT, stat + ST_SS1 * MROWS, FF}; pg8::gemm_phase<pg8::EpiSwiGLU, pg8::StaticOrder, true, true>(lds, g, S, E, wave_s); }
-    grid.sync();
+        pg8::EpiSwiGLU E{ACT, stat + ST_SS1 * MROWS, FF, (LAS float*)(lds + XCH_OFF)}; pg8::gemm_phase<pg8::EpiSwiGLU, pg8::StaticOrder, true, true>(lds, g, S, E, wave_s); }
+    xcd_barrier(xbar);
     for (int rep_ = 0; rep_ < NREP(2); ++rep_) { pg8::Gemm g{ACT, (const bf16*)(ws + WS_WD1), MROWS, DM, FF, FF}; pg8::StaticOrder S; S.init(MROWS, DM, G, bx);
-        pg8::EpiResid<0, true> E{in.x, XB, (rep_ + 1 < NREP(2)) ? nullptr : stat + ST_SS2 * MROWS, nullptr, nullptr}; pg8::gemm_phase<pg8::EpiResid<0, true>, pg8::StaticOrder, true, true>(lds, g, S, E, wave_s); }
-    grid.sync();
+        pg8::EpiResid<0, false> E{nullptr, XB, (rep_ + 1 < NREP(2)) ? nullptr : stat + ST_SS2 * MROWS, nullptr, nullptr}; pg8::gemm_phase<pg8::EpiResid<0, false>, pg8::StaticOrder, true, true, true>(lds, g, S, E, wave_s); }
+    xcd_barrier(xbar);
     for (int rep_ = 0; rep_ < NREP(3); ++rep_) { pg8::Gemm g{XB, (const bf16*)(ws + WS_WIN), MROWS, NIN, DM, DM}; pg8::StaticOrder S; S.init(MROWS, NIN, G, bx);
         pg8::EpiWin E{stat + ST_SS2 * MROWS, (bf16*)(ws + WS_UG), (bf16*)(ws + WS_Q), (bf16*)(ws + WS_K), (bf16*)(ws + WS_V), in.q_norm, in.k_norm, (LAS float*)(lds + XCH_OFF)};
         pg8::gemm_phase<pg8::EpiWin, pg8::StaticOrder, true, true>(lds, g, S, E, wave_s); }
-    grid.sync();
+    xcd_barrier(xbar);
     { FRESH_IDS
         for (int itt = bx; itt < (512 + 2048) * P4_REP; itt += G) { const int it = itt % (512 + 2048);
             if (it < 512) ssm_unit(ws, lds, it >> 6, it & 63, lane, wave);
             else { const int a = it - 512; attn_unit(ws, lds, a >> 8, (a >> 5) & 7, a & 31, tid, lane, wave, itt >= (512 + 2048) * (P4_REP - 1)); }
         }
     }
-    grid.sync();
+    xcd_barrier(xbar);
     if (PH(5)) { pg8::Gemm g{(const bf16*)(ws + WS_Z), (const bf16*)(ws + WS_WGLU), MROWS, SSMW, SSMW, SSMW}; pg8::StaticOrder S; S.init(MROWS, SSMW, G, bx);
         pg8::EpiGlu E{(const bf16*)(ws + WS_Z), in.b_glu, YMIX, stat + ST_SSM * MROWS}; pg8::gemm_phase<pg8::EpiGlu, pg8::StaticOrder, true, true>(lds, g, S, E, wave_s); }
-    grid.sync();
+    xcd_barrier(xbar);
     if (PH(6)) { pg8::Gemm g{YMIX, (const bf16*)(ws + WS_WOUT), MROWS, DM, DM, DM / 2}; pg8::SplitOrder S; S.base.init(MROWS, DM, G, bx);
         pg8::EpiResid<1, false> E{nullptr, XB, stat + ST_SS3 * MROWS, stat + ST_SSM * MROWS, stat + ST_SB * MROWS}; pg8::gemm_phase<pg8::EpiResid<1, false>, pg8::SplitOrder, true, true>(lds, g, S, E, wave_s); }
-    grid.sync();
+    xcd_barrier(xbar);
     if (PH(7)) { pg8::Gemm g{XB, (const bf16*)(ws + WS_WGU2), MROWS, 2 * FF, DM, DM}; pg8::StaticOrder S; S.init(MROWS, 2 * FF, G, bx);
-        pg8::EpiSwiGLU E{ACT, stat + ST_SS3 * MROWS, FF}; pg8::gemm_phase<pg8::EpiSwiGLU, pg8::StaticOrder, true, true>(lds, g, S, E, wave_s); }
-    grid.sync();
+        pg8::EpiSwiGLU E{ACT, stat + ST_SS3 * MROWS, FF, (LAS float*)(lds + XCH_OFF)}; pg8::gemm_phase<pg8::EpiSwiGLU, pg8::StaticOrder, true, true>(lds, g, S, E, wave_s); }
+    xcd_barrier(xbar);
     if (PH(8)) { pg8::Gemm g{ACT, (const bf16*)(ws + WS_WD2), MROWS, DM, FF, FF}; pg8::StaticOrder S; S.init(MROWS, DM, G, bx);
-        pg8::EpiResid<0, false> E{nullptr, XB, stat + ST_SS4 * MROWS, nullptr, nullptr}; pg8::gemm_phase<pg8::EpiResid<0, false>, pg8::StaticOrder, true, true>(lds, g, S, E, wave_s); }
-    grid.sync();
+        pg8::EpiResid<0, false> E{nullptr, XB, stat + ST_SS4 * MROWS, nullptr, nullptr}; pg8::gemm_phase<pg8::EpiResid<0, false>, pg8::StaticOrder, true, true, true>(lds, g, S, E, wave_s); }
+    xcd_barrier(xbar);
     if (PH(9)) { pg8::Gemm g{(const bf16*)(ws + WS_PB), (const bf16*)(ws + WS_WPP), MROWS, DM, PLE, PLE}; pg8::StaticOrder S; S.init(MROWS, DM, G, bx);
         pg8::EpiPlain E{YMIX, DM}; pg8::gemm_phase<pg8::EpiPlain, pg8::StaticOrder, true, true>(lds, g, S, E, wave_s); }
     asm volatile("s_waitcnt vmcnt(0)" ::: "memory"); __syncthreads();
     if (PH(10)) { pg8::Gemm g{XB, (const bf16*)(ws + WS_WPG), MROWS, DM, DM, DM}; pg8::StaticOrder S; S.init(MROWS, DM, G, bx);
         pg8::EpiPle E{YMIX, stat + ST_SS4 * MROWS, (bf16*)(ws + WS_E), stat + ST_SSE * MROWS}; pg8::gemm_phase<pg8::EpiPle, pg8::StaticOrder, true, true>(lds, g, S, E, wave_s); }
-    grid.sync();
+    xcd_barrier(xbar);
     if (PH(11)) { FRESH_IDS const bf16* E = (const bf16*)(ws + WS_E); const float* sse = stat + ST_SSE * MROWS; const int gw = bx * NWAVES + wave, NGW = G * NWAVES;
         for (int m = gw; m < MROWS; m += NGW) { const float r = pg8::rstd_of(sse[m], 1.0f / 2048.0f); GAS f32x4* xr = (GAS f32x4*)(out + (size_t)m * DM) + lane; const GAS v2u* xbr = (const GAS v2u*)(XB + (size_t)m * DM) + lane; const GAS v2u* er = (const GAS v2u*)(E + (size_t)m * DM) + lane;
             const GAS f32x4* gp = (const GAS f32x4*)in.ple_post + lane;
```

After: 5.529 ms. 1.03x faster.
